# Kernel tuning notes

Measured on AMD Instinct MI355X. Metric: run time of the kernel, lower is better.

Reference implementation:

```python
"""One inference step of a hybrid decoder trunk (DEPTH layers) serving two request groups with the same weights.

Layer (pre-RMSNorm, plain residual adds):
  x = x + 1/2 * SwiGLU_1(RMSNorm(x))                      # macaron half-step FFN before mixing
  h = RMSNorm(x); z = h @ w_in                            # ONE combined input projection
  z -> [q (8x64) | k (2x64) | v (2x64) | u (512) | gv (512)] # columns partitioned among head groups
  head group A: sliding-window (128) GQA with rotary + learned per-head sinks, banded 128-query blocks
  head group B: chunked gMLP spatial gating, chunks of 128: gelu(u) * (tril(W_s) @ RMSNorm(gelu(gv)) + b)
  x = x + w_out @ concat(RMSNorm(A), RMSNorm(B))           # ONE output projection
  x = x + 1/2 * SwiGLU_2(RMSNorm(x))                      # macaron half-step FFN after mixing
Final RMSNorm after the stack.

Inputs:
  x_prompt    (BATCH, SEQ, D_MODEL)            positions 0..SEQ-1
  x_sample    (DEC_BATCH, DEC_SEQ, D_MODEL)    positions PAST_LEN..PAST_LEN+DEC_SEQ-1
  cache_k_win (DEPTH, DEC_BATCH, min(WINDOW,PAST_LEN), N_KV, HEAD_DIM)  rotated keys of the last window positions
  cache_v_win (DEPTH, DEC_BATCH, min(WINDOW,PAST_LEN), N_KV, HEAD_DIM)
  weights (leading DEPTH axis except norm_final)
Outputs (tuple):
  y_prompt          (BATCH, SEQ, D_MODEL)
  y_sample          (DEC_BATCH, DEC_SEQ, D_MODEL)
  new_k_win_prompt  (DEPTH, BATCH, min(WINDOW,SEQ), N_KV, HEAD_DIM)
  new_v_win_prompt  (DEPTH, BATCH, min(WINDOW,SEQ), N_KV, HEAD_DIM)
  new_k_win_sample  (DEPTH, DEC_BATCH, min(WINDOW,PAST_LEN), N_KV, HEAD_DIM)
  new_v_win_sample  (DEPTH, DEC_BATCH, min(WINDOW,PAST_LEN), N_KV, HEAD_DIM)
  new_gv_prompt     (DEPTH, BATCH, CHUNK, G_HEADS, G_DIM)   gMLP v rows of the prompt's last chunk
  new_gv_sample     (DEPTH, DEC_BATCH, DEC_SEQ, G_HEADS, G_DIM)  gMLP v rows of the new chunk opened at PAST_LEN
"""
import jax, jax.numpy as jnp
from jax import lax

D_MODEL = 1024
BATCH = 4
SEQ = 4096
DEPTH = 1
DEC_BATCH = 128
DEC_SEQ = 4
PAST_LEN = 16384

D_MIX = D_MODEL
D_ATTN = D_MIX // 2
D_GMLP = D_MIX - D_ATTN
HEAD_DIM = 64
N_HEADS = D_ATTN // HEAD_DIM
N_KV = 2
GQA = N_HEADS // N_KV
WINDOW = 128
ROPE_THETA = 10000.0
CHUNK = 128
G_DIM = 64
G_HEADS = D_GMLP // G_DIM
D_FF = 2816
EPS = 1e-6
Q_W = N_HEADS * HEAD_DIM
KV_W = N_KV * HEAD_DIM
D_IN = Q_W + 2 * KV_W + 2 * D_GMLP


def _rmsnorm(x, g):
    xf = x.astype(jnp.float32)
    y = xf * lax.rsqrt(jnp.mean(xf * xf, axis=-1, keepdims=True) + EPS)
    return (y * g.astype(jnp.float32)).astype(x.dtype)


def _rope(x, pos):
    inv_freq = ROPE_THETA ** (-jnp.arange(0, HEAD_DIM, 2, dtype=jnp.float32) / HEAD_DIM)
    ang = pos.astype(jnp.float32)[:, None] * inv_freq[None, :]
    c = jnp.cos(ang)[:, None, :]
    s = jnp.sin(ang)[:, None, :]
    xf = x.astype(jnp.float32)
    x1, x2 = xf[..., :HEAD_DIM // 2], xf[..., HEAD_DIM // 2:]
    return jnp.concatenate([x1 * c - x2 * s, x2 * c + x1 * s], axis=-1).astype(x.dtype)


def _ffn_half(x, g, wg, wu, wd):
    h = _rmsnorm(x, g)
    return x + 0.5 * ((jax.nn.silu(h @ wg) * (h @ wu)) @ wd)


def _in_proj(h, w_in, g_v):
    z = h @ w_in
    lead = z.shape[:-1]
    i1 = Q_W
    i2 = i1 + KV_W
    i3 = i2 + KV_W
    i4 = i3 + D_GMLP
    q = z[..., :i1].reshape(*lead, N_HEADS, HEAD_DIM)
    k = z[..., i1:i2].reshape(*lead, N_KV, HEAD_DIM)
    v = z[..., i2:i3].reshape(*lead, N_KV, HEAD_DIM)
    u = jax.nn.gelu(z[..., i3:i4])
    gv = _rmsnorm(jax.nn.gelu(z[..., i4:]), g_v).reshape(*lead, G_HEADS, G_DIM)
    return q, k, v, u, gv


def _sink_attend(q, k, v, valid, sinks):
    s = jnp.einsum('...qkgd,...skd->...kgqs', q, k).astype(jnp.float32) * (HEAD_DIM ** -0.5)
    s = jnp.where(valid, s, -jnp.inf)
    sink = jnp.broadcast_to(sinks.astype(jnp.float32).reshape(N_KV, GQA, 1, 1), s.shape[:-1] + (1,))
    p = jax.nn.softmax(jnp.concatenate([s, sink], axis=-1), axis=-1)[..., :-1]
    return jnp.einsum('...kgqs,...skd->...qkgd', p.astype(v.dtype), v)


def _swa_prompt(q, k, v, sinks):
    B, S = q.shape[:2]
    nb = S // WINDOW
    qb = q.reshape(B, nb, WINDOW, N_KV, GQA, HEAD_DIM)
    kp = jnp.pad(k, ((0, 0), (WINDOW, 0), (0, 0), (0, 0)))
    vp = jnp.pad(v, ((0, 0), (WINDOW, 0), (0, 0), (0, 0)))
    kb = jnp.concatenate([kp[:, :S].reshape(B, nb, WINDOW, N_KV, HEAD_DIM),
                          k.reshape(B, nb, WINDOW, N_KV, HEAD_DIM)], axis=2)
    vb = jnp.concatenate([vp[:, :S].reshape(B, nb, WINDOW, N_KV, HEAD_DIM),
                          v.reshape(B, nb, WINDOW, N_KV, HEAD_DIM)], axis=2)
    qi = jnp.arange(WINDOW)
    sj = jnp.arange(2 * WINDOW)
    n = jnp.arange(nb)
    dist = WINDOW + qi[:, None] - sj[None, :]
    kpos = (n[:, None] - 1) * WINDOW + sj[None, :]
    valid = ((dist >= 0) & (dist < WINDOW))[None] & (kpos >= 0)[:, None, :]
    o = _sink_attend(qb, kb, vb, valid[None, :, None, None], sinks)
    return o.reshape(B, S, Q_W)


def _swa_sample(q, k_all, v_all, kpos, qpos, sinks):
    Bd, T = q.shape[:2]
    qg = q.reshape(Bd, T, N_KV, GQA, HEAD_DIM)
    dist = qpos[:, None] - kpos[None, :]
    valid = (dist >= 0) & (dist < WINDOW)
    o = _sink_attend(qg, k_all, v_all, valid, sinks)
    return o.reshape(Bd, T, Q_W)


def _gmlp(u, gv, ws, b_s):
    B, L = u.shape[:2]
    c = min(L, CHUNK)
    vb = gv.reshape(B, L // c, c, G_HEADS, G_DIM)
    mixed = jnp.einsum('hts,bnshd->bnthd', ws[:, :c, :c], vb) + b_s[:, :c].T[None, None, :, :, None]
    return u * mixed.reshape(B, L, D_GMLP)


def _out_proj(ya, yg, g_a, g_g, w_out):
    return jnp.concatenate([_rmsnorm(ya, g_a), _rmsnorm(yg, g_g)], axis=-1) @ w_out


def setup_inputs(seed: int = 0) -> dict:
    key = jax.random.key(seed)
    ks = jax.random.split(key, 24)
    f32 = jnp.float32
    w_buf = min(WINDOW, PAST_LEN)

    def nrm(k, shape, scale):
        return jax.random.normal(k, shape, f32) * scale

    def gain(k, shape):
        return 1.0 + 0.02 * jax.random.normal(k, shape, f32)

    return {
        "x_prompt": nrm(ks[0], (BATCH, SEQ, D_MODEL), 1.0),
        "x_sample": nrm(ks[1], (DEC_BATCH, DEC_SEQ, D_MODEL), 1.0),
        "cache_k_win": nrm(ks[2], (DEPTH, DEC_BATCH, w_buf, N_KV, HEAD_DIM), 1.0),
        "cache_v_win": nrm(ks[3], (DEPTH, DEC_BATCH, w_buf, N_KV, HEAD_DIM), 1.0),
        "norm_ffn1": gain(ks[4], (DEPTH, D_MODEL)),
        "ffn1_gate": nrm(ks[5], (DEPTH, D_MODEL, D_FF), D_MODEL ** -0.5),
        "ffn1_up": nrm(ks[6], (DEPTH, D_MODEL, D_FF), D_MODEL ** -0.5),
        "ffn1_down": nrm(ks[7], (DEPTH, D_FF, D_MODEL), D_FF ** -0.5),
        "norm_mix": gain(ks[8], (DEPTH, D_MODEL)),
        "w_in": nrm(ks[9], (DEPTH, D_MODEL, D_IN), D_MODEL ** -0.5),
        "attn_sinks": nrm(ks[10], (DEPTH, N_HEADS), 0.5),
        "gmlp_v_norm": gain(ks[11], (DEPTH, D_GMLP)),
        "gmlp_w_s": nrm(ks[12], (DEPTH, G_HEADS, CHUNK, CHUNK), CHUNK ** -0.5),
        "gmlp_b_s": gain(ks[13], (DEPTH, G_HEADS, CHUNK)),
        "norm_attn_out": gain(ks[14], (DEPTH, D_ATTN)),
        "norm_gmlp_out": gain(ks[15], (DEPTH, D_GMLP)),
        "w_out": nrm(ks[16], (DEPTH, D_MIX, D_MODEL), D_MIX ** -0.5),
        "norm_ffn2": gain(ks[17], (DEPTH, D_MODEL)),
        "ffn2_gate": nrm(ks[18], (DEPTH, D_MODEL, D_FF), D_MODEL ** -0.5),
        "ffn2_up": nrm(ks[19], (DEPTH, D_MODEL, D_FF), D_MODEL ** -0.5),
        "ffn2_down": nrm(ks[20], (DEPTH, D_FF, D_MODEL), D_FF ** -0.5),
        "norm_final": gain(ks[21], (D_MODEL,)),
    }


def reference(x_prompt, x_sample, cache_k_win, cache_v_win, norm_ffn1, ffn1_gate, ffn1_up, ffn1_down,
              norm_mix, w_in, attn_sinks, gmlp_v_norm, gmlp_w_s, gmlp_b_s, norm_attn_out, norm_gmlp_out,
              w_out, norm_ffn2, ffn2_gate, ffn2_up, ffn2_down, norm_final):
    S = x_prompt.shape[1]
    T = x_sample.shape[1]
    w_buf = cache_k_win.shape[2]
    pos_p = jnp.arange(S, dtype=jnp.int32)
    pos_s = PAST_LEN + jnp.arange(T, dtype=jnp.int32)
    kpos_s = jnp.concatenate([PAST_LEN - w_buf + jnp.arange(w_buf, dtype=jnp.int32), pos_s])
    tril = jnp.tril(jnp.ones((CHUNK, CHUNK), dtype=bool))

    hp, hs = x_prompt, x_sample
    kwp, vwp, kws, vws, gvp, gvs = [], [], [], [], [], []
    for l in range(DEPTH):
        hp = _ffn_half(hp, norm_ffn1[l], ffn1_gate[l], ffn1_up[l], ffn1_down[l])
        hs = _ffn_half(hs, norm_ffn1[l], ffn1_gate[l], ffn1_up[l], ffn1_down[l])
        ws = jnp.where(tril, gmlp_w_s[l], jnp.zeros((), gmlp_w_s.dtype))

        q, k, v, u, gv = _in_proj(_rmsnorm(hp, norm_mix[l]), w_in[l], gmlp_v_norm[l])
        q = _rope(q, pos_p)
        k = _rope(k, pos_p)
        ya = _swa_prompt(q, k, v, attn_sinks[l])
        yg = _gmlp(u, gv, ws, gmlp_b_s[l])
        hp = hp + _out_proj(ya, yg, norm_attn_out[l], norm_gmlp_out[l], w_out[l])
        kwp.append(k[:, -min(WINDOW, S):])
        vwp.append(v[:, -min(WINDOW, S):])
        gvp.append(gv[:, -CHUNK:])

        q, k, v, u, gv = _in_proj(_rmsnorm(hs, norm_mix[l]), w_in[l], gmlp_v_norm[l])
        q = _rope(q, pos_s)
        k = _rope(k, pos_s)
        k_all = jnp.concatenate([cache_k_win[l].astype(k.dtype), k], axis=1)
        v_all = jnp.concatenate([cache_v_win[l].astype(v.dtype), v], axis=1)
        ya = _swa_sample(q, k_all, v_all, kpos_s, pos_s, attn_sinks[l])
        yg = _gmlp(u, gv, ws, gmlp_b_s[l])
        hs = hs + _out_proj(ya, yg, norm_attn_out[l], norm_gmlp_out[l], w_out[l])
        kws.append(k_all[:, -w_buf:])
        vws.append(v_all[:, -w_buf:])
        gvs.append(gv)

        hp = _ffn_half(hp, norm_ffn2[l], ffn2_gate[l], ffn2_up[l], ffn2_down[l])
        hs = _ffn_half(hs, norm_ffn2[l], ffn2_gate[l], ffn2_up[l], ffn2_down[l])

    y_prompt = _rmsnorm(hp, norm_final)
    y_sample = _rmsnorm(hs, norm_final)
    return (y_prompt, y_sample, jnp.stack(kwp), jnp.stack(vwp), jnp.stack(kws), jnp.stack(vws),
            jnp.stack(gvp), jnp.stack(gvs))
```

## Files before the change

kernel.hip:

```cpp
#include <hip/hip_runtime.h>
#include <cstdio>
#include <cstdint>
#include <cmath>
namespace pg8 {
#define PG8_LAS __attribute__((address_space(3)))
typedef unsigned short bf16_t;
typedef short bf16x8 __attribute__((ext_vector_type(8)));
typedef float f32x4 __attribute__((ext_vector_type(4)));
typedef unsigned u32x4 __attribute__((ext_vector_type(4)));
constexpr int BM = 256, BK = 64, HALF = 128, HTB = HALF * BK * 2  , STAGE_BYTES = 8 * HTB, NXCD = 8, WGM = 8;

__host__ __device__ __forceinline__ int lds_byte(int r, int c) { const int st = (r >> 4) * 2 + (c >> 5), rr = r & 15, cc = c & 31, ob = rr * 64 + cc * 2; return st * 1024 + (ob ^ (((ob >> 9) & 1) << 5)); }
__host__ __device__ __forceinline__ void stage_rc(int b, int& R, int& C) { const int st = b / 1024, sb = b % 1024, swz = sb ^ (((sb >> 9) & 1) << 5); R = (st >> 1) * 16 + swz / 64; C = (st & 1) * 32 + (swz % 64) / 2; }
__host__ __device__ __forceinline__ int perm32(int rho) { const int n = rho >> 4, i = rho & 15; return 8 * (i >> 2) + 4 * n + (i & 3); }

struct Unit { int pm, pn; };
struct Gemm { const bf16_t* A; const bf16_t* Bt; int M, N, K; };

struct StaticOrder {
    int nM, nN, nwg, G, c;
    __host__ __device__ void init(int M, int N, int G_, int c_) { nM = M / BM; nN = N / BM; nwg = nM * nN; G = G_; c = c_; }
    __host__ __device__ bool next(int i, Unit& u) const {
        const long L = (long)i * G + c; if (L >= nwg) return false;
        int wgid = (int)L; { const int q = nwg / NXCD, r = nwg % NXCD, xcd = wgid % NXCD, off = wgid / NXCD; wgid = (xcd < r ? xcd * (q + 1) : r * (q + 1) + (xcd - r) * q) + off; }
        const int nig = WGM * nN, gid = wgid / nig, fm = gid * WGM, gsz = (nM - fm) < WGM ? (nM - fm) : WGM;
        u.pm = fm + ((wgid % nig) % gsz); u.pn = (wgid % nig) / gsz; return true;
    }
    __device__ __forceinline__ void a_ready(const Unit&) const {}
    __device__ __forceinline__ void done(const Unit&) const {}
};

__device__ __forceinline__ unsigned cvt_pk_bf16(float lo, float hi) { unsigned r; asm volatile("v_cvt_pk_bf16_f32 %0, %1, %2" : "=v"(r) : "v"(lo), "v"(hi)); return r; }
typedef float f32x2 __attribute__((ext_vector_type(2)));
constexpr float LOG2E = 1.4426950408889634f;
constexpr float RMS_EPS = 1e-6f;
__device__ __forceinline__ float xsum4(float s) { s += __shfl_xor(s, 16); s += __shfl_xor(s, 32); return s; }
__device__ __forceinline__ float row_rscale16(const float* ss, int row, int fq) {
    const f32x4 v = *(const f32x4*)(ss + (size_t)row * 16 + 4 * fq);
    const float s = xsum4((v[0] + v[1]) + (v[2] + v[3]));
    return __builtin_amdgcn_rsqf(s * (1.0f / 1024.0f) + RMS_EPS);
}
__device__ __forceinline__ float silu_mul(float g, float u) { return g * u * __builtin_amdgcn_rcpf(1.0f + __builtin_amdgcn_exp2f(-LOG2E * g)); }
__device__ __forceinline__ float gelu_tanh(float x) {
    const float t = x * (1.0f + 0.044715f * x * x);
    return x * __builtin_amdgcn_rcpf(1.0f + __builtin_amdgcn_exp2f(-2.0f * 0.7978845608028654f * LOG2E * t));
}
__device__ __forceinline__ u32x4 pack8(const f32x4& a, const f32x4& b) { u32x4 w; w.x = cvt_pk_bf16(a[0], a[1]); w.y = cvt_pk_bf16(a[2], a[3]); w.z = cvt_pk_bf16(b[0], b[1]); w.w = cvt_pk_bf16(b[2], b[3]); return w; }

template <bool SCALED> struct EpiSwiGLU {
    static constexpr bool PERM = true, AFTER_DRAIN = false;
    bf16_t* H; int ldh; const float* ss;
    __device__ __forceinline__ void operator()(const f32x4 (&acc)[2][2][4][2], const Unit& u, int wr, int wc, int fr, int fq) const {
        const int row0 = u.pm * BM + wr * 64 + fr, col0 = u.pn * HALF + wc * 32 + 8 * fq;
        float rsv[2][4];
#pragma unroll
        for (int ai = 0; ai < 2; ++ai)
#pragma unroll
            for (int m = 0; m < 4; ++m) rsv[ai][m] = SCALED ? row_rscale16(ss, row0 + ai * HALF + m * 16, fq) : 1.0f;
#pragma unroll
        for (int ai = 0; ai < 2; ++ai)
#pragma unroll
            for (int m = 0; m < 4; ++m) { const int row = row0 + ai * HALF + m * 16;
                const float rs = rsv[ai][m];
                f32x4 h[2];
#pragma unroll
                for (int n = 0; n < 2; ++n) { const f32x4 g = acc[ai][0][m][n] * rs, v = acc[ai][1][m][n] * rs;
#pragma unroll
                    for (int i = 0; i < 4; ++i) h[n][i] = silu_mul(g[i], v[i]); }
                *(u32x4*)(H + (size_t)row * ldh + col0) = pack8(h[0], h[1]); }
    }
};

template <int RES, bool WX, bool WB> struct EpiRes {
    static constexpr bool PERM = true, AFTER_DRAIN = false;
    const float* res_p; const float* res_s;
    int split_pm; float* X; bf16_t* XB; float* ss; float scale;
    __device__ __forceinline__ float apply4(int row, int col, const f32x4& v) const {
        typedef unsigned u32x2_ __attribute__((ext_vector_type(2)));
        const size_t off = (size_t)row * 1024 + col; f32x4 r;
        if (RES == 0) r = *(const f32x4*)(res_s + off);
        else { const u32x2_ w = *(const u32x2_*)(XB + off); r = (f32x4){__builtin_bit_cast(float, w.x << 16), __builtin_bit_cast(float, w.x & 0xffff0000u), __builtin_bit_cast(float, w.y << 16), __builtin_bit_cast(float, w.y & 0xffff0000u)}; }
        const f32x4 o = r + v * scale;
        if (WX) *(f32x4*)(X + off) = o;
        if (WB) { u32x2_ w; w.x = cvt_pk_bf16(o[0], o[1]); w.y = cvt_pk_bf16(o[2], o[3]); *(u32x2_*)(XB + off) = w; }
        return (o[0] * o[0] + o[1] * o[1]) + (o[2] * o[2] + o[3] * o[3]);
    }
    __device__ __forceinline__ void operator()(const f32x4 (&acc)[2][2][4][2], const Unit& u, int wr, int wc, int fr, int fq) const {
        const int row0 = u.pm * BM + wr * 64 + fr, col0 = u.pn * BM + wc * 32 + 8 * fq;
        const float* rb = (u.pm < split_pm) ? res_p : res_s;
#pragma unroll
        for (int ai = 0; ai < 2; ++ai)
#pragma unroll
            for (int m = 0; m < 4; ++m) { const int row = row0 + ai * HALF + m * 16; const size_t off = (size_t)row * 1024 + col0; float q = 0.f;
#pragma unroll
                for (int bj = 0; bj < 2; ++bj) {
                    f32x4 r0, r1;
                    if (RES == 0) { r0 = *(const f32x4*)(rb + off + bj * HALF); r1 = *(const f32x4*)(rb + off + bj * HALF + 4); }
                    else { const u32x4 w = *(const u32x4*)(XB + off + bj * HALF);
                        r0 = (f32x4){__builtin_bit_cast(float, w.x << 16), __builtin_bit_cast(float, w.x & 0xffff0000u), __builtin_bit_cast(float, w.y << 16), __builtin_bit_cast(float, w.y & 0xffff0000u)};
                        r1 = (f32x4){__builtin_bit_cast(float, w.z << 16), __builtin_bit_cast(float, w.z & 0xffff0000u), __builtin_bit_cast(float, w.w << 16), __builtin_bit_cast(float, w.w & 0xffff0000u)}; }
                    const f32x4 o0 = r0 + acc[ai][bj][m][0] * scale, o1 = r1 + acc[ai][bj][m][1] * scale;
                    q += (o0[0] * o0[0] + o0[1] * o0[1]) + (o0[2] * o0[2] + o0[3] * o0[3]); q += (o1[0] * o1[0] + o1[1] * o1[1]) + (o1[2] * o1[2] + o1[3] * o1[3]);
                    if (WX) { *(f32x4*)(X + off + bj * HALF) = o0; *(f32x4*)(X + off + bj * HALF + 4) = o1; }
                    if (WB) *(u32x4*)(XB + off + bj * HALF) = pack8(o0, o1); }
                q = xsum4(q);
                if (fq == 0) ss[(size_t)row * 16 + u.pn * 4 + wc] = q; }
    }
};

struct EpiInProj {
    static constexpr bool PERM = true, AFTER_DRAIN = false;
    bf16_t* Z; const float* ss1; const float* rope; float* ssv; float* outb; long o_kp, o_ks, d_p, d_s;
    __device__ __forceinline__ void operator()(const f32x4 (&acc)[2][2][4][2], const Unit& u, int wr, int wc, int fr, int fq) const {
        const int row0 = u.pm * BM + wr * 64 + fr, pn = u.pn, cb = pn * BM + wc * 64 + 8 * fq;
        const bool rot = (pn < 2) || (pn == 2 && wc < 2);
        float rsv[2][4];
#pragma unroll
        for (int ai = 0; ai < 2; ++ai)
#pragma unroll
            for (int m = 0; m < 4; ++m) rsv[ai][m] = row_rscale16(ss1, row0 + ai * HALF + m * 16, fq);
#pragma unroll
        for (int ai = 0; ai < 2; ++ai)
#pragma unroll
            for (int m = 0; m < 4; ++m) { const int row = row0 + ai * HALF + m * 16;
                const float rs = rsv[ai][m];
                f32x4 a0 = acc[ai][0][m][0] * rs, a1 = acc[ai][0][m][1] * rs, b0 = acc[ai][1][m][0] * rs, b1 = acc[ai][1][m][1] * rs;
                if (rot) {
                    const int pi = (row < 16384) ? (row & 4095) : (4096 + (row & 3));
                    const float* ct = rope + (size_t)pi * 64 + 8 * fq;
                    const f32x4 c0 = *(const f32x4*)(ct), c1 = *(const f32x4*)(ct + 4), s0 = *(const f32x4*)(ct + 32), s1 = *(const f32x4*)(ct + 36);
                    const f32x4 x0 = a0 * c0 - b0 * s0, x1 = a1 * c1 - b1 * s1, y0 = b0 * c0 + a0 * s0, y1 = b1 * c1 + a1 * s1;
                    a0 = x0; a1 = x1; b0 = y0; b1 = y1;
                    if (pn < 2) { const float qs = 0.125f * LOG2E; a0 = a0 * qs; a1 = a1 * qs; b0 = b0 * qs; b1 = b1 * qs; }
                } else if (pn >= 3) {
#pragma unroll
                    for (int i = 0; i < 4; ++i) { a0[i] = gelu_tanh(a0[i]); a1[i] = gelu_tanh(a1[i]); b0[i] = gelu_tanh(b0[i]); b1[i] = gelu_tanh(b1[i]); }
                    if (pn >= 5) {
                        float q = (a0[0] * a0[0] + a0[1] * a0[1]) + (a0[2] * a0[2] + a0[3] * a0[3]); q += (a1[0] * a1[0] + a1[1] * a1[1]) + (a1[2] * a1[2] + a1[3] * a1[3]);
                        q += (b0[0] * b0[0] + b0[1] * b0[1]) + (b0[2] * b0[2] + b0[3] * b0[3]); q += (b1[0] * b1[0] + b1[1] * b1[1]) + (b1[2] * b1[2] + b1[3] * b1[3]);
                        q = xsum4(q);
                        if (fq == 0) ssv[(size_t)row * 8 + (pn - 5) * 4 + wc] = q; }
                }
                if (pn == 2) {
                    const bool smp = (u.pm >= 64); float* ob = outb + (smp ? o_ks : o_kp) + ((wc >= 2) ? (smp ? d_s : d_p) : 0); const int kvh = wc & 1; bool wr_ = false; size_t o = 0;
                    if (u.pm >= 64) { const int bs = (row - 16384) >> 2, t = row & 3; o = ((size_t)(bs * 128 + 124 + t) * 2 + kvh) * 64 + 8 * fq; wr_ = true; }
                    else if ((u.pm & 15) == 15 && ai == 1) { const int bp = row >> 12, t = (row & 4095) - 3968; o = ((size_t)(bp * 128 + t) * 2 + kvh) * 64 + 8 * fq; wr_ = true; }
                    if (wr_) { *(f32x4*)(ob + o) = a0; *(f32x4*)(ob + o + 4) = a1; *(f32x4*)(ob + o + 32) = b0; *(f32x4*)(ob + o + 36) = b1; }
                }
                bf16_t* zr = Z + (size_t)row * 1792 + cb;
                *(u32x4*)(zr) = pack8(a0, a1); *(u32x4*)(zr + 32) = pack8(b0, b1); }
    }
};
template <class Epi, class Sched, bool ALIGN_EPI = false, bool SP2 = false>
__device__ __forceinline__ void gemm_phase(PG8_LAS unsigned char* lds, const Gemm g, const Sched& S, const Epi& E) {
    const int tid = threadIdx.x, wid = __builtin_amdgcn_readfirstlane(tid >> 6), lane = tid & 63, wr = wid >> 2, wc = wid & 3, fr = lane & 15, fq = lane >> 4;
    const int K = g.K, nt = K / BK;
    unsigned voffA[2], voffB[2];
#pragma unroll
    for (int i = 0; i < 2; ++i) { int R, C; stage_rc(tid * 16 + i * 8192, R, C); const int Rb = Epi::PERM ? ((R & ~31) + perm32(R & 31)) : R;
        voffA[i] = (unsigned)(R * K + C) * 2u; voffB[i] = (unsigned)(Rb * K + C) * 2u; }
    const size_t kstep = (size_t)(BK * 2);
    const size_t hstep = (size_t)HALF * K * 2;
    const size_t tstep = 2 * hstep;
    const unsigned ldsw = (unsigned)wid * 1024u;
    const int aoff = lds_byte(wr * 64 + fr, fq * 8), boff = lds_byte(wc * 32 + fr, fq * 8);
#define PG8_SA(b, h) (((b) * 2 + (h)) * HTB)
#define PG8_SB(b, h) ((4 + (b) * 2 + (h)) * HTB)
#define PG8_STAGE(bufoff, gbase, voff) do { _Pragma("unroll") for (int _i = 0; _i < 2; ++_i) \
        __builtin_amdgcn_global_load_lds((const unsigned*)((const char*)(gbase) + (voff)[_i]), (PG8_LAS unsigned*)(lds + (bufoff) + ldsw + _i * 8192), 16, 0, 0); } while (0)
#define PG8_LDA(dst, b, h) do { _Pragma("unroll") for (int m = 0; m < 4; ++m) _Pragma("unroll") for (int k = 0; k < 2; ++k) dst[m][k] = *(const PG8_LAS bf16x8*)(lds + PG8_SA(b, h) + aoff + m * 2048 + k * 1024); } while (0)
#define PG8_LDB(dst, b, h) do { _Pragma("unroll") for (int n = 0; n < 2; ++n) _Pragma("unroll") for (int k = 0; k < 2; ++k) dst[n][k] = *(const PG8_LAS bf16x8*)(lds + PG8_SB(b, h) + boff + n * 2048 + k * 1024); } while (0)
#define PG8_MMA(ai, bj, At, Bt) do { __builtin_amdgcn_s_setprio(1); _Pragma("unroll") for (int m = 0; m < 4; ++m) _Pragma("unroll") for (int n = 0; n < 2; ++n) _Pragma("unroll") for (int k = 0; k < 2; ++k) \
        acc[ai][bj][m][n] = __builtin_amdgcn_mfma_f32_16x16x32_bf16(Bt[n][k], At[m][k], acc[ai][bj][m][n], 0, 0, 0); __builtin_amdgcn_s_setprio(0); } while (0)
#define PG8_WAIT_V(n) asm volatile("s_waitcnt vmcnt(" #n ")" ::: "memory")
#define PG8_WAIT_L(n) asm volatile("s_waitcnt lgkmcnt(" #n ")" ::: "memory")
#define PG8_BAR __builtin_amdgcn_s_barrier()
#define PG8_SCHED __builtin_amdgcn_sched_barrier(0)
    Unit cur, nxt; int ui = 0;
    if (!S.next(0, cur)) return;
    f32x4 acc[2][2][4][2];
#pragma unroll
    for (int a = 0; a < 2; ++a)
#pragma unroll
        for (int b = 0; b < 2; ++b)
#pragma unroll
            for (int m = 0; m < 4; ++m)
#pragma unroll
                for (int n = 0; n < 2; ++n) acc[a][b][m][n] = (f32x4){0.f, 0.f, 0.f, 0.f};
    bf16x8 At[4][2], B0[2][2], B1[2][2];
    const char* cA = (const char*)g.A + (size_t)cur.pm * tstep; const char* cB = (const char*)g.Bt + (size_t)cur.pn * tstep;
    S.a_ready(cur);
    if constexpr (SP2) {
        PG8_STAGE(PG8_SB(0, 0), cB, voffB); PG8_STAGE(PG8_SB(0, 1), cB + hstep, voffB); PG8_STAGE(PG8_SA(0, 0), cA, voffA); PG8_STAGE(PG8_SA(0, 1), cA + hstep, voffA);
        if (wr == 1) PG8_BAR;
        PG8_WAIT_V(2); PG8_BAR;
        PG8_STAGE(PG8_SB(1, 0), cB + kstep, voffB); PG8_STAGE(PG8_SA(1, 0), cA + kstep, voffA); PG8_STAGE(PG8_SB(1, 1), cB + hstep + kstep, voffB);
        PG8_WAIT_V(6); PG8_BAR;
    } else {
        PG8_STAGE(PG8_SB(0, 0), cB, voffB); PG8_STAGE(PG8_SA(0, 0), cA, voffA); PG8_STAGE(PG8_SB(0, 1), cB + hstep, voffB); PG8_STAGE(PG8_SA(0, 1), cA + hstep, voffA);
        if (wr == 1) PG8_BAR;
        PG8_WAIT_V(4); PG8_BAR;
        PG8_STAGE(PG8_SB(1, 0), cB + kstep, voffB); PG8_STAGE(PG8_SA(1, 0), cA + kstep, voffA); PG8_STAGE(PG8_SB(1, 1), cB + hstep + kstep, voffB);
        PG8_WAIT_V(6); PG8_BAR;
    }
    for (;;) {
        const bool has_next = S.next(ui + 1, nxt);
        const char* nA = has_next ? (const char*)g.A + (size_t)nxt.pm * tstep : cA; const char* nB = has_next ? (const char*)g.Bt + (size_t)nxt.pn * tstep : cB;
        for (int t = 0; t < nt; t += 2) {
            const bool last = (t == nt - 2);
            const char* a1 = cA + (size_t)(t + 1) * kstep;
            const char* a2 = last ? nA : cA + (size_t)(t + 2) * kstep; const char* b2 = last ? nB : cB + (size_t)(t + 2) * kstep;
            const char* a3 = a2 + kstep; const char* b3 = b2 + kstep;
            if (last && has_next) S.a_ready(nxt);
            if constexpr (SP2) {
            PG8_LDB(B0, 0, 0); PG8_LDB(B1, 0, 1); PG8_SCHED; PG8_LDA(At, 0, 0); PG8_STAGE(PG8_SA(1, 1), a1 + hstep, voffA);
            PG8_WAIT_V(8); PG8_WAIT_L(0); PG8_BAR; PG8_MMA(0, 0, At, B0); PG8_MMA(0, 1, At, B1); PG8_BAR; PG8_SCHED;
            PG8_LDA(At, 0, 1); PG8_STAGE(PG8_SB(0, 0), b2, voffB); PG8_STAGE(PG8_SB(0, 1), b2 + hstep, voffB); PG8_STAGE(PG8_SA(0, 0), a2, voffA);
            PG8_WAIT_V(8); PG8_WAIT_L(0); PG8_BAR; PG8_MMA(1, 0, At, B0); PG8_MMA(1, 1, At, B1); PG8_BAR; PG8_SCHED;
            PG8_LDB(B0, 1, 0); PG8_LDB(B1, 1, 1); PG8_SCHED; PG8_LDA(At, 1, 0); PG8_STAGE(PG8_SA(0, 1), a2 + hstep, voffA);
            PG8_WAIT_V(8); PG8_WAIT_L(0); PG8_BAR; PG8_MMA(0, 0, At, B0); PG8_MMA(0, 1, At, B1); PG8_BAR; PG8_SCHED;
            PG8_LDA(At, 1, 1); PG8_STAGE(PG8_SB(1, 0), b3, voffB); PG8_STAGE(PG8_SB(1, 1), b3 + hstep, voffB); PG8_STAGE(PG8_SA(1, 0), a3, voffA);
            PG8_WAIT_V(8); PG8_WAIT_L(0); PG8_BAR; PG8_MMA(1, 0, At, B0); PG8_MMA(1, 1, At, B1); PG8_BAR; PG8_SCHED;
            } else {
            PG8_LDB(B0, 0, 0); PG8_SCHED; PG8_LDA(At, 0, 0); PG8_STAGE(PG8_SA(1, 1), a1 + hstep, voffA);
            PG8_WAIT_L(8); PG8_BAR; PG8_WAIT_L(0); PG8_MMA(0, 0, At, B0); PG8_BAR; PG8_SCHED;
            PG8_LDB(B1, 0, 1); PG8_STAGE(PG8_SB(0, 0), b2, voffB);
            PG8_BAR; PG8_WAIT_L(0); PG8_MMA(0, 1, At, B1); PG8_BAR;
            PG8_LDA(At, 0, 1); PG8_STAGE(PG8_SA(0, 0), a2, voffA);
            PG8_BAR; PG8_WAIT_L(0); PG8_MMA(1, 0, At, B0); PG8_BAR; PG8_SCHED;
            PG8_STAGE(PG8_SB(0, 1), b2 + hstep, voffB);
            PG8_WAIT_V(6); PG8_BAR; PG8_MMA(1, 1, At, B1); PG8_BAR;
            PG8_LDB(B0, 1, 0); PG8_SCHED; PG8_LDA(At, 1, 0); PG8_STAGE(PG8_SA(0, 1), a2 + hstep, voffA);
            PG8_WAIT_L(8); PG8_BAR; PG8_WAIT_L(0); PG8_MMA(0, 0, At, B0); PG8_BAR; PG8_SCHED;
            PG8_LDB(B1, 1, 1); PG8_STAGE(PG8_SB(1, 0), b3, voffB);
            PG8_BAR; PG8_WAIT_L(0); PG8_MMA(0, 1, At, B1); PG8_BAR;
            PG8_LDA(At, 1, 1); PG8_STAGE(PG8_SA(1, 0), a3, voffA);
            PG8_BAR; PG8_WAIT_L(0); PG8_MMA(1, 0, At, B0); PG8_BAR; PG8_SCHED;
            PG8_STAGE(PG8_SB(1, 1), b3 + hstep, voffB);
            PG8_WAIT_V(6); PG8_BAR; PG8_MMA(1, 1, At, B1); PG8_BAR;
            }
        }
        if constexpr (ALIGN_EPI) { if (wr == 0) PG8_BAR; }
#if PROBE == 4
        if constexpr (!Epi::AFTER_DRAIN) { E(acc, cur, wr, wc, fr, fq); asm volatile("" ::: "memory"); }
#endif
        if constexpr (!Epi::AFTER_DRAIN) { E(acc, cur, wr, wc, fr, fq); S.done(cur); }
        if (!has_next) break;
#pragma unroll
        for (int a = 0; a < 2; ++a)
#pragma unroll
            for (int b = 0; b < 2; ++b)
#pragma unroll
                for (int m = 0; m < 4; ++m)
#pragma unroll
                    for (int n = 0; n < 2; ++n) acc[a][b][m][n] = (f32x4){0.f, 0.f, 0.f, 0.f};
        cur = nxt; cA = nA; cB = nB; ++ui;
        if constexpr (ALIGN_EPI) { if (wr == 1) PG8_BAR; }
    }
    PG8_WAIT_V(0);
    if constexpr (!ALIGN_EPI) { if (wr == 0) PG8_BAR; }
    PG8_BAR;
    if constexpr (Epi::AFTER_DRAIN) { E.fused(acc, cur, wr, wc, fr, fq, lds, wid, lane); S.done(cur); }
#undef PG8_SA
#undef PG8_SB
#undef PG8_STAGE
#undef PG8_LDA
#undef PG8_LDB
#undef PG8_MMA
#undef PG8_WAIT_V
#undef PG8_WAIT_L
#undef PG8_BAR
#undef PG8_SCHED
}
}

#ifndef PROBE
#define PROBE 0
#endif
#ifndef PG8_SP2
#define PG8_SP2 true
#endif
#ifndef PG8_ALIGN
#define PG8_ALIGN true
#endif
#ifndef MK_N_LAUNCHES
#define MK_N_LAUNCHES 1
#endif
constexpr int NWAVES = 8;
constexpr int N_PHASES = 9;
constexpr int N_LAUNCHES = MK_N_LAUNCHES;
constexpr int DM = 1024, FF = 2816, NGU = 2 * FF, DIN = 1792;
constexpr int MP = 16384, MS = 512, M = MP + MS;
constexpr int ZQ = 0, ZK = 512, ZV = 640, ZU = 768, ZG = 1280;
constexpr float EPS = 1e-6f, LOG2E_F = 1.4426950408889634f;
constexpr size_t O_Y = 0, O_KP = 17301504, O_VP = 17367040, O_KS = 17432576, O_VS = 19529728, O_GP = 21626880, O_GS = 21889024, O_END = 22151168;
constexpr size_t MiB = 1u << 20;
constexpr size_t WS_CTL = 0, CTL_ZERO_BYTES = 1 * MiB;
constexpr size_t WS_WGU1 = 1 * MiB, WS_WD1 = 12 * MiB, WS_WIN = 18 * MiB, WS_WOUT = 22 * MiB, WS_WGU2 = 24 * MiB, WS_WD2 = 35 * MiB;
constexpr size_t WS_TRIL = 41 * MiB, WS_ROPE = 42 * MiB, WS_SS1 = 44 * MiB, WS_SS2 = 46 * MiB, WS_SS3 = 48 * MiB, WS_SSV = 50 * MiB;
constexpr size_t WS_XB = 52 * MiB;
constexpr size_t WS_H = 86 * MiB;
constexpr size_t WS_Z = WS_H, WS_AO = WS_H + (size_t)M * DIN * 2;
constexpr size_t WS_END = WS_H + (size_t)M * FF * 2;
static_assert(WS_AO + (size_t)M * DM * 2 <= WS_END && WS_END <= 256 * MiB && WS_XB + (size_t)M * DM * 2 <= WS_H, "d_ws map");
static_assert(WS_WGU1 + (size_t)NGU * DM * 2 <= WS_WD1 && WS_WD1 + (size_t)DM * FF * 2 <= WS_WIN && WS_WIN + (size_t)DIN * DM * 2 <= WS_WOUT && WS_WGU2 + (size_t)NGU * DM * 2 <= WS_WD2 && WS_WD2 + (size_t)DM * FF * 2 <= WS_TRIL, "weights map");
static_assert(WS_ROPE + 4100 * 64 * 4 <= WS_SS1 && WS_SS1 + (size_t)M * 64 <= WS_SS2 && WS_SSV + (size_t)M * 32 <= WS_XB, "small tables map");
constexpr int CW_TMO = 0, CW_CODE = 1, CW_BAR = 4096;
constexpr int RING_OFF = 0, PHASE_BYTES = 139264;
constexpr int XCH_OFF = 135168;
constexpr int LDSCTL_OFF = PHASE_BYTES, MISC_OFF = LDSCTL_OFF + 320;
constexpr int LDS_BYTES = 147456;
static_assert(MISC_OFF + 128 <= LDS_BYTES && XCH_OFF + 4096 <= PHASE_BYTES, "LDS map");

#define GAS __attribute__((address_space(1)))
#define LAS __attribute__((address_space(3)))
typedef unsigned short bf16;
typedef unsigned v4u __attribute__((ext_vector_type(4)));
typedef unsigned v2u __attribute__((ext_vector_type(2)));
typedef float f32x4 __attribute__((ext_vector_type(4)));
typedef short bf16x8 __attribute__((ext_vector_type(8)));
typedef short s16x4 __attribute__((ext_vector_type(4)));
typedef GAS unsigned gu32;
typedef GAS unsigned long long gu64;
#define RLX_AGENT __ATOMIC_RELAXED, __HIP_MEMORY_SCOPE_AGENT
#define LDS_WAIT() asm volatile("s_waitcnt lgkmcnt(0)" ::: "memory")
#define VM_WAIT() asm volatile("s_waitcnt vmcnt(0)" ::: "memory")
__device__ __forceinline__ unsigned f2bf(float f) { unsigned u = __builtin_bit_cast(unsigned, f); return (u + 0x7fffu + ((u >> 16) & 1u)) >> 16; }
__device__ __forceinline__ unsigned pk2(float lo, float hi) { return f2bf(lo) | (f2bf(hi) << 16); }
__device__ __forceinline__ float bf_lo(unsigned w) { return __builtin_bit_cast(float, w << 16); }
__device__ __forceinline__ float bf_hi(unsigned w) { return __builtin_bit_cast(float, w & 0xffff0000u); }
__device__ __forceinline__ float xs4(float s) { s += __shfl_xor(s, 16); s += __shfl_xor(s, 32); return s; }
__device__ __forceinline__ float wave_sum(float v) {
#pragma unroll
    for (int o = 1; o < 64; o <<= 1) v += __shfl_xor(v, o);
    return v;
}
#define XB_TMO      128
#define XB_XCNT(j)  (256  + 64 * (j))
#define XB_XSUB(j)  (1280 + 64 * (j))
#define XB_XGEN(j)  (2304 + 64 * (j))
#define XB_TOP      3328
#define XB_TOPGEN   3392
#define XCD_BAR_WORDS 3456
#define XB_SPIN_CAP (1u << 18)

__device__ __forceinline__ unsigned xb_ld(unsigned* p)              { return __hip_atomic_load(p, __ATOMIC_RELAXED, __HIP_MEMORY_SCOPE_AGENT); }
__device__ __forceinline__ unsigned xb_add(unsigned* p, unsigned v) { return __hip_atomic_fetch_add(p, v, __ATOMIC_RELAXED, __HIP_MEMORY_SCOPE_AGENT); }
__device__ __forceinline__ unsigned xb_xcc_id() { return (unsigned)__builtin_amdgcn_s_getreg((3 << 11) | 20) & 0xFu; }
#define XB_SPIN(cond, bar) do { unsigned _sp = 0; while (cond) { __builtin_amdgcn_s_sleep(1); \
    if ((++_sp & 255u) == 0u) { if (xb_ld(&(bar)[XB_TMO])) break; if (_sp > XB_SPIN_CAP) { atomicAdd(&(bar)[XB_TMO], 1u); break; } } } } while (0)

struct XcdBarrier {
    unsigned* bar; unsigned x;
    volatile LAS unsigned* st;
};

__device__ __forceinline__ XcdBarrier xcd_barrier_post(unsigned* bar, volatile LAS unsigned* st) {
    XcdBarrier b; b.bar = bar; b.x = xb_xcc_id(); b.st = st;
    if (threadIdx.x == 0) (void)xb_add(&bar[XB_XCNT(b.x)], 1u);
    return b;
}
__device__ __forceinline__ void xcd_barrier_complete(unsigned* bar, unsigned x, unsigned& nloc, unsigned& nx) {
    const unsigned G = gridDim.x * gridDim.y * gridDim.z;
    unsigned sum, cnt, mine, sp = 0u;
    for (;;) {
        sum = 0u; cnt = 0u; mine = 0u;
#pragma unroll
        for (unsigned j = 0; j < 16; ++j) { const unsigned c = xb_ld(&bar[XB_XCNT(j)]); sum += c; cnt += (c > 0u) ? 1u : 0u; mine = (j == x) ? c : mine; }
        if (sum == G) break;
        __builtin_amdgcn_s_sleep(1);
        if ((++sp & 255u) == 0u) { if (xb_ld(&bar[XB_TMO])) break; if (sp > XB_SPIN_CAP) { atomicAdd(&bar[XB_TMO], 1u); break; } }
    }
    nloc = mine > 0u ? mine : 1u; nx = cnt > 0u ? cnt : 1u;
}

__device__ __forceinline__ void xcd_barrier(const XcdBarrier& b) {
    asm volatile("s_waitcnt vmcnt(0)" ::: "memory");
    __syncthreads();
    if (threadIdx.x == 0) {
        unsigned* bar = b.bar;
        __builtin_amdgcn_s_waitcnt(0);
        unsigned nloc = b.st[0], nx = b.st[1];
        if (nloc == 0u) { xcd_barrier_complete(bar, b.x, nloc, nx); b.st[0] = nloc; b.st[1] = nx; }
        const unsigned old = xb_add(&bar[XB_XSUB(b.x)], 1u);
        const unsigned gen = old / nloc;
        if (old + 1u == (gen + 1u) * nloc) {
            __builtin_amdgcn_fence(__ATOMIC_RELEASE, "agent");
            asm volatile("s_waitcnt vmcnt(0)" ::: "memory");
            const unsigned og = xb_add(&bar[XB_TOP], 1u);
            const unsigned tg = og / nx;
            if (og + 1u == (tg + 1u) * nx) xb_add(&bar[XB_TOPGEN], 1u);
            else XB_SPIN(xb_ld(&bar[XB_TOPGEN]) == tg, bar);
            __builtin_amdgcn_fence(__ATOMIC_ACQUIRE, "agent");
            xb_add(&bar[XB_XGEN(b.x)], 1u);
            asm volatile("s_waitcnt vmcnt(0)" ::: "memory");
        } else {
            XB_SPIN(xb_ld(&bar[XB_XGEN(b.x)]) == gen, bar);
            __builtin_amdgcn_fence(__ATOMIC_ACQUIRE, "agent");
            asm volatile("s_waitcnt vmcnt(0)" ::: "memory");
        }
    }
    __syncthreads();
}


struct Frame {
    LAS unsigned char* lds;
    volatile LAS unsigned* MISC;
    gu32* ctl;
    int tid, lane, wave;
    int vcu, G;
    const float* in[22]; float* out; unsigned char* ws;
};
__constant__ float c_inv_freq[32] = {
    1.000000000e+00f, 7.498942018e-01f, 5.623413324e-01f, 4.216965139e-01f, 3.162277639e-01f, 2.371373773e-01f, 1.778279394e-01f, 1.333521456e-01f,
    1.000000015e-01f, 7.498942316e-02f, 5.623413250e-02f, 4.216964915e-02f, 3.162277490e-02f, 2.371373773e-02f, 1.778279431e-02f, 1.333521400e-02f,
    9.999999776e-03f, 7.498942316e-03f, 5.623413250e-03f, 4.216964822e-03f, 3.162277630e-03f, 2.371373819e-03f, 1.778279431e-03f, 1.333521446e-03f,
    1.000000047e-03f, 7.498941850e-04f, 5.623413017e-04f, 4.216965172e-04f, 3.162277571e-04f, 2.371373703e-04f, 1.778279402e-04f, 1.333521504e-04f };

__device__ __forceinline__ void p0_transpose_item(const float* W, int K, int N, bf16* WT, int mode, const float* gk, LAS float* scr, int item, int lane) {
    const int nblk = N / 32, kb = item / nblk, nb = item % nblk, k0 = 64 * kb, n0 = 32 * nb;
    int rb = n0;
    if (mode == 1) rb = 256 * (n0 >> 7) + (n0 & 127);
    else if (mode == 2) rb = 256 * (n0 >> 7) + 128 + (n0 & 127);
    else if (mode == 3) rb = (n0 & ~0xE0) | (((n0 >> 5) & 1) << 7) | (((n0 >> 6) & 3) << 5);
#pragma unroll 8
    for (int i = 0; i < 32; ++i) { const int kk = 2 * i + (lane >> 5); scr[kk * 33 + (lane & 31)] = W[(size_t)(k0 + kk) * N + n0 + (lane & 31)]; }
    LDS_WAIT(); asm volatile("" ::: "memory");
    const int c = lane & 7;
    float g8[8];
#pragma unroll
    for (int e = 0; e < 8; ++e) g8[e] = gk ? gk[k0 + 8 * c + e] : 1.0f;
#pragma unroll
    for (int j = 0; j < 4; ++j) { const int n = (lane >> 3) + 8 * j; const LAS float* s = scr + (8 * c) * 33 + n;
        v4u o; o.x = pk2(s[0 * 33] * g8[0], s[1 * 33] * g8[1]); o.y = pk2(s[2 * 33] * g8[2], s[3 * 33] * g8[3]); o.z = pk2(s[4 * 33] * g8[4], s[5 * 33] * g8[5]); o.w = pk2(s[6 * 33] * g8[6], s[7 * 33] * g8[7]);
        *(GAS v4u*)(WT + (size_t)(rb + n) * K + k0 + 8 * c) = o; }
    LDS_WAIT(); asm volatile("" ::: "memory");
}
__device__ __forceinline__ void rms_row_to_bf16(int lane, const float* xrow, const float* gain, bf16* orow) {
    const GAS f32x4* xr = (const GAS f32x4*)xrow + lane; const GAS f32x4* gr = (const GAS f32x4*)gain + lane;
    f32x4 v[4]; float s = 0.f;
#pragma unroll
    for (int j = 0; j < 4; ++j) { v[j] = xr[64 * j]; s += (v[j].x * v[j].x + v[j].y * v[j].y) + (v[j].z * v[j].z + v[j].w * v[j].w); }
    const float rs = 1.0f / sqrtf(wave_sum(s) * (1.f / DM) + EPS);
    GAS unsigned long long* o8 = (GAS unsigned long long*)orow + lane;
#pragma unroll
    for (int j = 0; j < 4; ++j) { const f32x4 g = gr[64 * j]; o8[64 * j] = (unsigned long long)pk2(v[j].x * rs * g.x, v[j].y * rs * g.y) | ((unsigned long long)pk2(v[j].z * rs * g.z, v[j].w * rs * g.w) << 32); }
}
__device__ __forceinline__ void sincos_d(float ang, float& sn, float& cs) {
    const double x = (double)ang; const double kd = __builtin_rint(x * 0.63661977236758134308);
    const double r = __builtin_fma(-kd, 6.123233995736766036e-17, __builtin_fma(-kd, 1.5707963267948966192, x)); const double r2 = r * r;
    double ps = -7.6471637318198164759e-13; ps = ps * r2 + 1.6059043836821614599e-10; ps = ps * r2 - 2.5052108385441718775e-08; ps = ps * r2 + 2.7557319223985890653e-06; ps = ps * r2 - 1.9841269841269841270e-04;
    ps = ps * r2 + 8.3333333333333333333e-03; ps = ps * r2 - 1.6666666666666666667e-01; const double s = r + r * r2 * ps;
    double pc = 4.7794773323873852974e-14; pc = pc * r2 - 1.1470745597729724714e-11; pc = pc * r2 + 2.0876756987868098979e-09; pc = pc * r2 - 2.7557319223985890653e-07; pc = pc * r2 + 2.4801587301587301587e-05;
    pc = pc * r2 - 1.3888888888888888889e-03; pc = pc * r2 + 4.1666666666666666667e-02; pc = pc * r2 - 0.5; const double c = 1.0 + r2 * pc;
    const int q = (int)kd & 3;
    const double ss = (q & 1) ? c : s, cc = (q & 1) ? s : c;
    sn = (float)((q & 2) ? -ss : ss); cs = (float)(((q + 1) & 2) ? -cc : cc);
}
__device__ __forceinline__ void p0_prologue(Frame& F) {
    LAS float* scr = (LAS float*)(F.lds + RING_OFF + F.wave * 16384);
    const int gw = F.vcu * NWAVES + F.wave, NGW = F.G * NWAVES;
    bf16* Wgu1 = (bf16*)(F.ws + WS_WGU1); bf16* Wd1 = (bf16*)(F.ws + WS_WD1); bf16* Win = (bf16*)(F.ws + WS_WIN); bf16* Wout = (bf16*)(F.ws + WS_WOUT); bf16* Wgu2 = (bf16*)(F.ws + WS_WGU2); bf16* Wd2 = (bf16*)(F.ws + WS_WD2);
    constexpr int I_GU = (DM / 64) * (FF / 32), I_D = (FF / 64) * (DM / 32), I_IN = (DM / 64) * (DIN / 32), I_OUT = (DM / 64) * (DM / 32);
    constexpr int NITEMS = 4 * I_GU + 2 * I_D + I_IN + I_OUT;
    for (int it = gw; it < NITEMS; it += NGW) {
        int r = it;
        if (r < I_GU) { p0_transpose_item(F.in[5], DM, FF, Wgu1, 1, nullptr, scr, r, F.lane); continue; } r -= I_GU;
        if (r < I_GU) { p0_transpose_item(F.in[6], DM, FF, Wgu1, 2, nullptr, scr, r, F.lane); continue; } r -= I_GU;
        if (r < I_D) { p0_transpose_item(F.in[7], FF, DM, Wd1, 0, nullptr, scr, r, F.lane); continue; } r -= I_D;
        if (r < I_IN) { p0_transpose_item(F.in[9], DM, DIN, Win, 3, F.in[8], scr, r, F.lane); continue; } r -= I_IN;
        if (r < I_OUT) { p0_transpose_item(F.in[16], DM, DM, Wout, 0, nullptr, scr, r, F.lane); continue; } r -= I_OUT;
        if (r < I_GU) { p0_transpose_item(F.in[18], DM, FF, Wgu2, 1, F.in[17], scr, r, F.lane); continue; } r -= I_GU;
        if (r < I_GU) { p0_transpose_item(F.in[19], DM, FF, Wgu2, 2, F.in[17], scr, r, F.lane); continue; } r -= I_GU;
        p0_transpose_item(F.in[20], FF, DM, Wd2, 0, nullptr, scr, r, F.lane);
    }
    bf16* XB = (bf16*)(F.ws + WS_XB);
    for (int m = gw; m < M; m += NGW) { const float* xr = (m < MP) ? F.in[0] + (size_t)m * DM : F.in[1] + (size_t)(m - MP) * DM; rms_row_to_bf16(F.lane, xr, F.in[4], XB + (size_t)m * DM); }
    float* rope = (float*)(F.ws + WS_ROPE);
    const int gt = F.vcu * (NWAVES * 64) + F.tid, NGT = F.G * NWAVES * 64;
    for (int e = gt; e < 4100 * 32; e += NGT) { const int pi = e >> 5, i = e & 31; const int pos = pi < 4096 ? pi : 16384 + (pi - 4096);
        const float ang = (float)pos * c_inv_freq[i]; float sn, cs; sincos_d(ang, sn, cs); rope[pi * 64 + i] = cs; rope[pi * 64 + 32 + i] = sn; }
    bf16* tril = (bf16*)(F.ws + WS_TRIL);
    for (int e = gt; e < 8 * 128 * 128; e += NGT) { const int s = e & 127, t = (e >> 7) & 127; tril[e] = (bf16)f2bf(s <= t ? F.in[12][e] : 0.f); }
}

constexpr int KVS = 160;
constexpr int GVS = 1056;
typedef short v4i16_t __attribute__((ext_vector_type(4)));
__device__ __forceinline__ s16x4 vtr(LAS const unsigned char* p) { return __builtin_bit_cast(s16x4, __builtin_amdgcn_ds_read_tr16_b64_v4i16((LAS v4i16_t*)p)); }
__device__ __forceinline__ unsigned cvtpk(float lo, float hi) { unsigned r; asm volatile("v_cvt_pk_bf16_f32 %0, %1, %2" : "=v"(r) : "v"(lo), "v"(hi)); return r; }
#define MFMA16(a, b, c) __builtin_amdgcn_mfma_f32_16x16x32_bf16((a), (b), (c), 0, 0, 0)
template <int K, class Epi> __device__ __forceinline__ void mini_gemm(LAS unsigned char* lds, const bf16* A, const bf16* Bt, int rowbase, int tile, const Epi& E, int tid, int wave, int lane) {
    constexpr int KW = K / 8, NKS = KW / 32, CH = 4, NCH = (NKS + CH - 1) / CH; static_assert(KW % 32 == 0 && NCH <= 3, "K / 8 must be a multiple of 32");
    const int rt = tile >> 4, ct = tile & 15, g = lane >> 4, fr = lane & 15;
    const bf16* ap = A + (size_t)(rt * 32 + fr) * K + wave * KW + 8 * g;
    const bf16* bp = Bt + (size_t)(ct * 64 + fr) * K + wave * KW + 8 * g;
    f32x4 acc[2][4];
#pragma unroll
    for (int i = 0; i < 2; ++i)
#pragma unroll
        for (int c = 0; c < 4; ++c) acc[i][c] = (f32x4){0.f, 0.f, 0.f, 0.f};
    bf16x8 fa[3][CH][2], fb[3][CH][4];
#define MINI_LOAD(ch) do { _Pragma("unroll") for (int k = 0; k < CH; ++k) if ((ch) * CH + k < NKS) { \
        _Pragma("unroll") for (int i = 0; i < 2; ++i) fa[ch][k][i] = *(const GAS bf16x8*)(ap + (size_t)i * 16 * K + ((ch) * CH + k) * 32); \
        _Pragma("unroll") for (int c = 0; c < 4; ++c) fb[ch][k][c] = *(const GAS bf16x8*)(bp + (size_t)c * 16 * K + ((ch) * CH + k) * 32); } } while (0)
#define MINI_MMA(ch) do { _Pragma("unroll") for (int k = 0; k < CH; ++k) if ((ch) * CH + k < NKS) { \
        _Pragma("unroll") for (int i = 0; i < 2; ++i) _Pragma("unroll") for (int c = 0; c < 4; ++c) acc[i][c] = MFMA16(fb[ch][k][c], fa[ch][k][i], acc[i][c]); } } while (0)
    MINI_LOAD(0); if (NCH > 1) MINI_LOAD(1);
    __builtin_amdgcn_sched_barrier(0);
    MINI_MMA(0);
    if (NCH > 2) { __builtin_amdgcn_sched_barrier(0); MINI_LOAD(2); __builtin_amdgcn_sched_barrier(0); }
    if (NCH > 1) MINI_MMA(1);
    if (NCH > 2) MINI_MMA(2);
#undef MINI_LOAD
#undef MINI_MMA
    LAS f32x4* P = (LAS f32x4*)lds;
#pragma unroll
    for (int i = 0; i < 2; ++i)
#pragma unroll
        for (int c = 0; c < 4; ++c) P[((wave * 2 + i) * 4 + c) * 64 + lane] = acc[i][c];
    __syncthreads();
    const int r = tid >> 4, cg = tid & 15; const int src = (((r >> 4) * 4 + (cg >> 2)) * 64) + (r & 15) + 16 * (cg & 3);
    f32x4 sum = P[src];
#pragma unroll
    for (int w = 1; w < 8; ++w) sum = sum + P[w * 512 + src];
    float q = E.apply4(rowbase + rt * 32 + r, ct * 64 + 4 * cg, sum);
    q += __shfl_xor(q, 1); q += __shfl_xor(q, 2); q += __shfl_xor(q, 4); q += __shfl_xor(q, 8);
    if (cg == 0) E.ss[(size_t)(rowbase + rt * 32 + r) * 16 + ct] = q;
    __syncthreads();
}

template <int NF> __device__ __forceinline__ void attn_core(f32x4 (&o)[4], bf16x8 qf0, bf16x8 qf1, LAS const unsigned char* kp, LAS const unsigned char* vp, int slot0, int slot_lo, int slot_hi, float sink2) {
    f32x4 s[NF];
#pragma unroll
    for (int f = 0; f < NF; ++f) { const bf16x8 k0 = *(const LAS bf16x8*)(kp + f * 16 * KVS), k1 = *(const LAS bf16x8*)(kp + f * 16 * KVS + 64);
        s[f] = MFMA16(k0, qf0, ((f32x4){0.f, 0.f, 0.f, 0.f})); s[f] = MFMA16(k1, qf1, s[f]); }
    float mx = sink2;
#pragma unroll
    for (int f = 0; f < NF; ++f)
#pragma unroll
        for (int r = 0; r < 4; ++r) { const int slot = slot0 + 16 * f + r; const float v = (slot >= slot_lo && slot <= slot_hi) ? s[f][r] : -INFINITY; s[f][r] = v; mx = fmaxf(mx, v); }
    mx = fmaxf(mx, __shfl_xor(mx, 16)); mx = fmaxf(mx, __shfl_xor(mx, 32));
    float l = 0.f;
#pragma unroll
    for (int f = 0; f < NF; ++f)
#pragma unroll
        for (int r = 0; r < 4; ++r) { const float p = __builtin_amdgcn_exp2f(s[f][r] - mx); s[f][r] = p; l += p; }
    l = xs4(l) + __builtin_amdgcn_exp2f(sink2 - mx);
#pragma unroll
    for (int d0 = 0; d0 < 4; ++d0) o[d0] = (f32x4){0.f, 0.f, 0.f, 0.f};
#pragma unroll
    for (int kk = 0; kk < (NF + 1) / 2; ++kk) { const int f0 = 2 * kk, f1 = (2 * kk + 1 < NF) ? 2 * kk + 1 : f0; const bool two = (2 * kk + 1 < NF);
        v4u pw; pw.x = cvtpk(s[f0][0], s[f0][1]); pw.y = cvtpk(s[f0][2], s[f0][3]); pw.z = two ? cvtpk(s[f1][0], s[f1][1]) : 0u; pw.w = two ? cvtpk(s[f1][2], s[f1][3]) : 0u;
        const bf16x8 pb = __builtin_bit_cast(bf16x8, pw);
#pragma unroll
        for (int d0 = 0; d0 < 4; ++d0) { const s16x4 lo = vtr(vp + f0 * 16 * KVS + d0 * 32), hi = vtr(vp + f1 * 16 * KVS + d0 * 32);
            const bf16x8 va = (bf16x8){lo[0], lo[1], lo[2], lo[3], hi[0], hi[1], hi[2], hi[3]};
            o[d0] = MFMA16(va, pb, o[d0]); } }
    const float inv = 1.0f / l;
#pragma unroll
    for (int d0 = 0; d0 < 4; ++d0) o[d0] = o[d0] * inv;
}

__device__ __forceinline__ void p4_attn_unit(Frame& F, int b, int j) {
    const bf16* Z = (const bf16*)(F.ws + WS_Z); bf16* AO = (bf16*)(F.ws + WS_AO);
    LAS unsigned char* Kl = F.lds; LAS unsigned char* Vl = F.lds + 2 * 192 * KVS; LAS float* xch = (LAS float*)(F.lds + XCH_OFF);
    const int lane = F.lane, w = F.wave, g = lane >> 4, ql = lane & 15;
    const int kb0 = 64 * j - 128;
    for (int i = F.tid; i < 192 * 32; i += NWAVES * 64) { const int slot = i >> 5, within = i & 31, pos = kb0 + slot;
        v4u v = (v4u){0u, 0u, 0u, 0u};
        if (pos >= 0) v = *(const GAS v4u*)(Z + (size_t)(b * 4096 + pos) * DIN + ZK + within * 8);
        LAS unsigned char* dst = ((within & 16) ? Vl : Kl) + ((within >> 3) & 1) * (192 * KVS) + slot * KVS + (within & 7) * 16;
        *(LAS v4u*)dst = v; }
    __syncthreads();
    const int kvh = w >> 2; const float sink2 = F.in[10][w] * LOG2E_F;
    LAS const unsigned char* Kb = Kl + kvh * (192 * KVS); LAS const unsigned char* Vb = Vl + kvh * (192 * KVS);
    const int smin = (kb0 < 0) ? -kb0 : 0;
    f32x4 o[4][4];
#pragma unroll
    for (int qf = 0; qf < 4; ++qf) {
        const size_t m = (size_t)b * 4096 + 64 * j + 16 * qf + ql;
        const bf16x8 qf0 = *(const GAS bf16x8*)(Z + m * DIN + ZQ + w * 64 + 8 * g), qf1 = *(const GAS bf16x8*)(Z + m * DIN + ZQ + w * 64 + 32 + 8 * g);
        const int lo = 16 * qf + ql + 1;
        attn_core<9>(o[qf], qf0, qf1, Kb + (16 * qf + ql) * KVS + 16 * g, Vb + (16 * qf + 4 * g + (ql >> 2)) * KVS + 8 * (ql & 3), 16 * qf + 4 * g, lo > smin ? lo : smin, 16 * qf + ql + 128, sink2);
        float q = 0.f;
#pragma unroll
        for (int d0 = 0; d0 < 4; ++d0) q += (o[qf][d0][0] * o[qf][d0][0] + o[qf][d0][1] * o[qf][d0][1]) + (o[qf][d0][2] * o[qf][d0][2] + o[qf][d0][3] * o[qf][d0][3]);
        q = xs4(q);
        if (g == 0) xch[(16 * qf + ql) * 8 + w] = q;
    }
    __syncthreads();
    const float* ga = F.in[14];
#pragma unroll
    for (int qf = 0; qf < 4; ++qf) {
        const f32x4 t0 = *(const LAS f32x4*)(xch + (16 * qf + ql) * 8), t1 = *(const LAS f32x4*)(xch + (16 * qf + ql) * 8 + 4);
        const float tot = ((t0[0] + t0[1]) + (t0[2] + t0[3])) + ((t1[0] + t1[1]) + (t1[2] + t1[3]));
        const float ra = 1.0f / sqrtf(tot * (1.0f / 512.0f) + EPS);
        const size_t m = (size_t)b * 4096 + 64 * j + 16 * qf + ql;
#pragma unroll
        for (int d0 = 0; d0 < 4; ++d0) { const int col = w * 64 + 16 * d0 + 4 * g; const f32x4 gn = *(const GAS f32x4*)(ga + col); const f32x4 v = o[qf][d0] * ra * gn;
            v2u pk; pk.x = cvtpk(v[0], v[1]); pk.y = cvtpk(v[2], v[3]); *(GAS v2u*)(AO + m * DM + col) = pk; }
    }
    __syncthreads();
}

__device__ __forceinline__ void p4_gmlp_unit(Frame& F, int b, int hc) {
    const bf16* Z = (const bf16*)(F.ws + WS_Z); bf16* AO = (bf16*)(F.ws + WS_AO); const float* ssv = (const float*)(F.ws + WS_SSV); const bf16* tril = (const bf16*)(F.ws + WS_TRIL);
    LAS unsigned char* Gl = F.lds; LAS float* xch = (LAS float*)(F.lds + XCH_OFF);
    const int lane = F.lane, w = F.wave, g = lane >> 4, ql = lane & 15;
    const int n = hc >> 1, half = hc & 1, ns = 64 * (half + 1); const size_t m0 = (size_t)b * 4096 + 128 * n;
    {
        const int cc = F.tid & 63; const f32x4 gv0 = *(const GAS f32x4*)(F.in[11] + 8 * cc), gv1 = *(const GAS f32x4*)(F.in[11] + 8 * cc + 4);
        const bool wout = (n == 31 && half == 1); float* ogp = F.out + O_GP;
        for (int sr = w; sr < ns; sr += NWAVES) { const size_t m = m0 + sr;
            const f32x4 p0 = *(const GAS f32x4*)(ssv + m * 8), p1 = *(const GAS f32x4*)(ssv + m * 8 + 4);
            const float rs = 1.0f / sqrtf((((p0[0] + p0[1]) + (p0[2] + p0[3])) + ((p1[0] + p1[1]) + (p1[2] + p1[3]))) * (1.0f / 512.0f) + EPS);
            const v4u raw = *(const GAS v4u*)(Z + m * DIN + ZG + 8 * cc);
            const f32x4 a = (f32x4){bf_lo(raw.x), bf_hi(raw.x), bf_lo(raw.y), bf_hi(raw.y)} * rs * gv0, c = (f32x4){bf_lo(raw.z), bf_hi(raw.z), bf_lo(raw.w), bf_hi(raw.w)} * rs * gv1;
            v4u pk; pk.x = cvtpk(a[0], a[1]); pk.y = cvtpk(a[2], a[3]); pk.z = cvtpk(c[0], c[1]); pk.w = cvtpk(c[2], c[3]);
            *(LAS v4u*)(Gl + sr * GVS + cc * 16) = pk;
            if (wout) { float* op = ogp + ((size_t)b * 128 + sr) * 512 + 8 * cc; *(GAS f32x4*)op = a; *(GAS f32x4*)(op + 4) = c; } }
    }
    __syncthreads();
    f32x4 y[4][4];
#pragma unroll
    for (int tf = 0; tf < 4; ++tf) {
        const int tc = 64 * half + 16 * tf + ql; const size_t mt = m0 + tc;
        const int nfr = 4 * half + tf + 1, npair = (nfr + 1) >> 1;
        f32x4 acc[4];
#pragma unroll
        for (int d0 = 0; d0 < 4; ++d0) acc[d0] = (f32x4){0.f, 0.f, 0.f, 0.f};
        const bf16* wrow = tril + ((size_t)w * 128 + tc) * 128 + 4 * g;
        LAS const unsigned char* gp = Gl + (4 * g + (ql >> 2)) * GVS + (w * 64 + 4 * (ql & 3)) * 2;
        for (int kk = 0; kk < npair; ++kk) { const int f0 = 2 * kk; const bool two = (2 * kk + 1 < nfr); const int f1 = two ? f0 + 1 : f0;
            v2u w0 = *(const GAS v2u*)(wrow + 16 * f0), w1 = *(const GAS v2u*)(wrow + 16 * f1); if (!two) w1 = (v2u){0u, 0u};
            const bf16x8 pb = __builtin_bit_cast(bf16x8, ((v4u){w0.x, w0.y, w1.x, w1.y}));
#pragma unroll
            for (int d0 = 0; d0 < 4; ++d0) { const s16x4 lo = vtr(gp + f0 * 16 * GVS + d0 * 32), hi = vtr(gp + f1 * 16 * GVS + d0 * 32);
                const bf16x8 va = (bf16x8){lo[0], lo[1], lo[2], lo[3], hi[0], hi[1], hi[2], hi[3]};
                acc[d0] = MFMA16(va, pb, acc[d0]); } }
        const float bias = F.in[13][w * 128 + tc]; float q = 0.f;
#pragma unroll
        for (int d0 = 0; d0 < 4; ++d0) { const v2u ur = *(const GAS v2u*)(Z + mt * DIN + ZU + w * 64 + 16 * d0 + 4 * g);
            const f32x4 uu = (f32x4){bf_lo(ur.x), bf_hi(ur.x), bf_lo(ur.y), bf_hi(ur.y)}; const f32x4 v = uu * (acc[d0] + bias); y[tf][d0] = v;
            q += (v[0] * v[0] + v[1] * v[1]) + (v[2] * v[2] + v[3] * v[3]); }
        q = xs4(q);
        if (g == 0) xch[(16 * tf + ql) * 8 + w] = q;
    }
    __syncthreads();
    const float* gg = F.in[15];
#pragma unroll
    for (int tf = 0; tf < 4; ++tf) {
        const f32x4 t0 = *(const LAS f32x4*)(xch + (16 * tf + ql) * 8), t1 = *(const LAS f32x4*)(xch + (16 * tf + ql) * 8 + 4);
        const float tot = ((t0[0] + t0[1]) + (t0[2] + t0[3])) + ((t1[0] + t1[1]) + (t1[2] + t1[3]));
        const float rg = 1.0f / sqrtf(tot * (1.0f / 512.0f) + EPS);
        const size_t mt = m0 + 64 * half + 16 * tf + ql;
#pragma unroll
        for (int d0 = 0; d0 < 4; ++d0) { const int col = w * 64 + 16 * d0 + 4 * g; const f32x4 gn = *(const GAS f32x4*)(gg + col); const f32x4 v = y[tf][d0] * rg * gn;
            v2u pk; pk.x = cvtpk(v[0], v[1]); pk.y = cvtpk(v[2], v[3]); *(GAS v2u*)(AO + mt * DM + 512 + col) = pk; }
    }
    __syncthreads();
}

__device__ __forceinline__ void p4_sample_unit(Frame& F, int b) {
    const bf16* Z = (const bf16*)(F.ws + WS_Z); bf16* AO = (bf16*)(F.ws + WS_AO); const float* ssv = (const float*)(F.ws + WS_SSV);
    LAS unsigned char* Kl = F.lds; LAS unsigned char* Vl = F.lds + 2 * 144 * KVS; LAS float* xch = (LAS float*)(F.lds + XCH_OFF); LAS float* xch2 = xch + 512;
    const int lane = F.lane, w = F.wave, g = lane >> 4, ql = lane & 15, tid = F.tid;
    const float* ck = F.in[2] + (size_t)b * 128 * 128; const float* cv = F.in[3] + (size_t)b * 128 * 128;
    float* oks = F.out + O_KS + (size_t)b * 128 * 128; float* ovs = F.out + O_VS + (size_t)b * 128 * 128;
    for (int i = tid; i < 128 * 32; i += NWAVES * 64) { const int jr = i >> 5, c = i & 31, kvh = c >> 4, d4 = (c & 15) * 4;
        const f32x4 vk = *(const GAS f32x4*)(ck + jr * 128 + c * 4), vv = *(const GAS f32x4*)(cv + jr * 128 + c * 4);
        v2u pk; pk.x = cvtpk(vk[0], vk[1]); pk.y = cvtpk(vk[2], vk[3]); *(LAS v2u*)(Kl + kvh * (144 * KVS) + jr * KVS + d4 * 2) = pk;
        v2u pv; pv.x = cvtpk(vv[0], vv[1]); pv.y = cvtpk(vv[2], vv[3]); *(LAS v2u*)(Vl + kvh * (144 * KVS) + jr * KVS + d4 * 2) = pv;
        if (jr >= 4) { *(GAS f32x4*)(oks + (jr - 4) * 128 + c * 4) = vk; *(GAS f32x4*)(ovs + (jr - 4) * 128 + c * 4) = vv; } }
    if (tid < 128) { const int t = tid >> 5, within = tid & 31;
        const v4u v = *(const GAS v4u*)(Z + (size_t)(MP + 4 * b + t) * DIN + ZK + within * 8);
        LAS unsigned char* dst = ((within & 16) ? Vl : Kl) + ((within >> 3) & 1) * (144 * KVS) + (128 + t) * KVS + (within & 7) * 16; *(LAS v4u*)dst = v; }
    else if (tid < 128 + 384) { const int e = tid - 128, r = e >> 5, within = e & 31;
        LAS unsigned char* dst = ((within & 16) ? Vl : Kl) + ((within >> 3) & 1) * (144 * KVS) + (132 + r) * KVS + (within & 7) * 16; *(LAS v4u*)dst = (v4u){0u, 0u, 0u, 0u}; }
    __syncthreads();
    f32x4 o[4]; const int t_q = ql & 3, hq = ql >> 2;
    if (w < 2) {
        const int h = 4 * w + hq; const size_t m = (size_t)MP + 4 * b + t_q; const float sink2 = F.in[10][h] * LOG2E_F;
        const bf16x8 qf0 = *(const GAS bf16x8*)(Z + m * DIN + ZQ + h * 64 + 8 * g), qf1 = *(const GAS bf16x8*)(Z + m * DIN + ZQ + h * 64 + 32 + 8 * g);
        attn_core<9>(o, qf0, qf1, Kl + w * (144 * KVS) + ql * KVS + 16 * g, Vl + w * (144 * KVS) + (4 * g + (ql >> 2)) * KVS + 8 * (ql & 3), 4 * g, t_q + 1, t_q + 128, sink2);
        float q = 0.f;
#pragma unroll
        for (int d0 = 0; d0 < 4; ++d0) q += (o[d0][0] * o[d0][0] + o[d0][1] * o[d0][1]) + (o[d0][2] * o[d0][2] + o[d0][3] * o[d0][3]);
        q = xs4(q); q += __shfl_xor(q, 4); q += __shfl_xor(q, 8);
        if (lane < 4) xch[lane * 8 + w] = q;
    }
    const int c = tid; float gvn[4], yg[4];
    {
        const float gvc = F.in[11][c]; float* ogs = F.out + O_GS + (size_t)b * 4 * 512;
#pragma unroll
        for (int s = 0; s < 4; ++s) { const size_t m = (size_t)MP + 4 * b + s;
            const f32x4 p0 = *(const GAS f32x4*)(ssv + m * 8), p1 = *(const GAS f32x4*)(ssv + m * 8 + 4);
            const float rs = 1.0f / sqrtf((((p0[0] + p0[1]) + (p0[2] + p0[3])) + ((p1[0] + p1[1]) + (p1[2] + p1[3]))) * (1.0f / 512.0f) + EPS);
            const float raw = __builtin_bit_cast(float, (unsigned)Z[m * DIN + ZG + c] << 16); gvn[s] = raw * rs * gvc; ogs[s * 512 + c] = gvn[s]; }
#pragma unroll
        for (int t = 0; t < 4; ++t) { const size_t m = (size_t)MP + 4 * b + t; float mix = F.in[13][w * 128 + t];
#pragma unroll
            for (int s = 0; s <= t; ++s) mix += F.in[12][((size_t)w * 128 + t) * 128 + s] * gvn[s];
            const float uu = __builtin_bit_cast(float, (unsigned)Z[m * DIN + ZU + c] << 16); yg[t] = uu * mix;
            const float q = wave_sum(yg[t] * yg[t]); if (lane == 0) xch2[t * 8 + w] = q; }
    }
    __syncthreads();
    if (w < 2) {
        const int h = 4 * w + hq; const size_t m = (size_t)MP + 4 * b + t_q;
        const float tot = xch[t_q * 8] + xch[t_q * 8 + 1]; const float ra = 1.0f / sqrtf(tot * (1.0f / 512.0f) + EPS);
#pragma unroll
        for (int d0 = 0; d0 < 4; ++d0) { const int col = h * 64 + 16 * d0 + 4 * g; const f32x4 gn = *(const GAS f32x4*)(F.in[14] + col); const f32x4 v = o[d0] * ra * gn;
            v2u pk; pk.x = cvtpk(v[0], v[1]); pk.y = cvtpk(v[2], v[3]); *(GAS v2u*)(AO + m * DM + col) = pk; }
    }
    {
        const float ggc = F.in[15][c];
#pragma unroll
        for (int t = 0; t < 4; ++t) { const size_t m = (size_t)MP + 4 * b + t; float tot = 0.f;
#pragma unroll
            for (int k = 0; k < 8; ++k) tot += xch2[t * 8 + k];
            const float rg = 1.0f / sqrtf(tot * (1.0f / 512.0f) + EPS); AO[m * DM + 512 + c] = (bf16)f2bf(yg[t] * rg * ggc); }
    }
    __syncthreads();
}

__device__ __forceinline__ void p8_final(Frame& F) {
    const int gw = F.vcu * NWAVES + F.wave, NGW = F.G * NWAVES; const float* ss3 = (const float*)(F.ws + WS_SS3); const GAS f32x4* gr = (const GAS f32x4*)F.in[21] + F.lane;
    f32x4 gn[4];
#pragma unroll
    for (int j = 0; j < 4; ++j) gn[j] = gr[64 * j];
    for (int m = gw; m < M; m += NGW) {
        const f32x4 p0 = *(const GAS f32x4*)(ss3 + (size_t)m * 16), p1 = *(const GAS f32x4*)(ss3 + (size_t)m * 16 + 4), p2 = *(const GAS f32x4*)(ss3 + (size_t)m * 16 + 8), p3 = *(const GAS f32x4*)(ss3 + (size_t)m * 16 + 12);
        const float tot = (((p0[0] + p0[1]) + (p0[2] + p0[3])) + ((p1[0] + p1[1]) + (p1[2] + p1[3]))) + (((p2[0] + p2[1]) + (p2[2] + p2[3])) + ((p3[0] + p3[1]) + (p3[2] + p3[3])));
        const float rs = 1.0f / sqrtf(tot * (1.0f / DM) + EPS);
        GAS f32x4* xr = (GAS f32x4*)(F.out + (size_t)m * DM) + F.lane;
#pragma unroll
        for (int j = 0; j < 4; ++j) xr[64 * j] = xr[64 * j] * rs * gn[j];
    }
}

struct Args { const float* in[22]; float* out; unsigned char* ws; int ph_lo, ph_hi, li, pad; };
__global__ void __launch_bounds__(NWAVES * 64, 2) mk_fwd(Args args) {
    extern __shared__ __attribute__((aligned(16))) unsigned char lds[];
    Frame F;
    F.lds = (LAS unsigned char*)lds;
    F.MISC = (volatile LAS unsigned*)(F.lds + MISC_OFF);
    F.tid = threadIdx.x; F.lane = F.tid & 63; F.wave = __builtin_amdgcn_readfirstlane(F.tid >> 6);
    F.G = gridDim.x; { const int bx = blockIdx.x; F.vcu = (F.G % 8 == 0) ? (bx % 8) * (F.G / 8) + bx / 8 : bx; }
    unsigned char* ws = args.ws; F.ws = ws; F.out = args.out;
    F.ctl = (gu32*)(ws + WS_CTL);
#pragma unroll
    for (int i = 0; i < 22; ++i) F.in[i] = args.in[i];
    for (int u = F.tid; u < (LDS_BYTES - LDSCTL_OFF) / 4; u += NWAVES * 64) ((LAS unsigned*)(F.lds + LDSCTL_OFF))[u] = 0u;
    __syncthreads();
    XcdBarrier bar; bar.bar = (unsigned*)(F.ctl + CW_BAR); bar.x = 0; bar.st = nullptr;
    if (N_LAUNCHES == 1) bar = xcd_barrier_post((unsigned*)(F.ctl + CW_BAR), F.MISC + 8);
#define GRID_BAR() do { if (N_LAUNCHES == 1) xcd_barrier(bar); } while (0)
    const int lo = args.ph_lo, hi = args.ph_hi;
#define IN(k) (lo <= (k) && (k) < hi)
#define BOTH(k) (IN(k) && IN((k) + 1))
    bf16* XB = (bf16*)(ws + WS_XB); bf16* HB = (bf16*)(ws + WS_H); bf16* ZB = (bf16*)(ws + WS_Z); bf16* AO = (bf16*)(ws + WS_AO);
    float* SS1 = (float*)(ws + WS_SS1); float* SS2 = (float*)(ws + WS_SS2); float* SS3 = (float*)(ws + WS_SS3); float* SSV = (float*)(ws + WS_SSV);
    float* X = F.out + O_Y;

    if (IN(0)) { p0_prologue(F);
#if PROBE == 5
        GRID_BAR(); p0_prologue(F);
#endif
        if (BOTH(0)) GRID_BAR(); }
    if (IN(1)) {
        pg8::Gemm g{XB, (const bf16*)(ws + WS_WGU1), M, NGU, DM}; pg8::StaticOrder S; S.init(M, NGU, F.G, (int)blockIdx.x);
        pg8::EpiSwiGLU<false> E{HB, FF, nullptr};
        pg8::gemm_phase<pg8::EpiSwiGLU<false>, pg8::StaticOrder, PG8_ALIGN, PG8_SP2>(F.lds + RING_OFF, g, S, E);
#if PROBE == 1
        GRID_BAR(); pg8::gemm_phase<pg8::EpiSwiGLU<false>, pg8::StaticOrder, PG8_ALIGN, PG8_SP2>(F.lds + RING_OFF, g, S, E);
#endif
        if (BOTH(1)) GRID_BAR();
    }
    if (IN(2)) {
        pg8::Gemm g{HB, (const bf16*)(ws + WS_WD1), MP, DM, FF}; pg8::StaticOrder S; S.init(MP, DM, F.G, (int)blockIdx.x);
        pg8::EpiRes<0, false, true> E{F.in[0], F.in[1] - (size_t)MP * DM, MP / 256, nullptr, XB, SS1, 0.5f};
        pg8::gemm_phase<pg8::EpiRes<0, false, true>, pg8::StaticOrder, PG8_ALIGN, PG8_SP2>(F.lds + RING_OFF, g, S, E);
        for (int t = F.vcu; t < 256; t += F.G) mini_gemm<FF>(F.lds + RING_OFF, HB + (size_t)MP * FF, (const bf16*)(ws + WS_WD1), MP, t, E, F.tid, F.wave, F.lane);
#if PROBE == 2
        GRID_BAR(); pg8::gemm_phase<pg8::EpiRes<0, false, true>, pg8::StaticOrder, PG8_ALIGN, PG8_SP2>(F.lds + RING_OFF, g, S, E);
#endif
#if PROBE == 3
        GRID_BAR(); for (int t = F.vcu; t < 256; t += F.G) mini_gemm<FF>(F.lds + RING_OFF, HB + (size_t)MP * FF, (const bf16*)(ws + WS_WD1), MP, t, E, F.tid, F.wave, F.lane);
#endif
        if (BOTH(2)) GRID_BAR();
    }
    if (IN(3)) {
        pg8::Gemm g{XB, (const bf16*)(ws + WS_WIN), M, DIN, DM}; pg8::StaticOrder S; S.init(M, DIN, F.G, (int)blockIdx.x);
        pg8::EpiInProj E{ZB, SS1, (const float*)(ws + WS_ROPE), SSV, F.out, (long)O_KP, (long)O_KS, (long)(O_VP - O_KP), (long)(O_VS - O_KS)};
        pg8::gemm_phase<pg8::EpiInProj, pg8::StaticOrder, PG8_ALIGN, PG8_SP2>(F.lds + RING_OFF, g, S, E);
#if PROBE == 7
        GRID_BAR(); pg8::gemm_phase<pg8::EpiInProj, pg8::StaticOrder, PG8_ALIGN, PG8_SP2>(F.lds + RING_OFF, g, S, E);
#endif
        if (BOTH(3)) GRID_BAR();
    }
    if (IN(4)) {
        for (int u = F.vcu; u < 128; u += F.G) p4_sample_unit(F, u);
        for (int u = F.vcu; u < 256; u += F.G) p4_attn_unit(F, u >> 6, u & 63);
        for (int u = F.vcu; u < 256; u += F.G) p4_gmlp_unit(F, u >> 6, u & 63);
#if PROBE == 6
        GRID_BAR();
        for (int u = F.vcu; u < 128; u += F.G) p4_sample_unit(F, u);
        for (int u = F.vcu; u < 256; u += F.G) p4_attn_unit(F, u >> 6, u & 63);
        for (int u = F.vcu; u < 256; u += F.G) p4_gmlp_unit(F, u >> 6, u & 63);
#endif
#if PROBE == 8
        GRID_BAR();
        for (int u = F.vcu; u < 256; u += F.G) p4_attn_unit(F, u >> 6, u & 63);
#endif
#if PROBE == 9
        GRID_BAR();
        for (int u = F.vcu; u < 256; u += F.G) p4_gmlp_unit(F, u >> 6, u & 63);
#endif
        if (BOTH(4)) GRID_BAR();
    }
    if (IN(5)) {
        pg8::Gemm g{AO, (const bf16*)(ws + WS_WOUT), MP, DM, DM}; pg8::StaticOrder S; S.init(MP, DM, F.G, (int)blockIdx.x);
        pg8::EpiRes<1, false, true> E{nullptr, nullptr, 1 << 30, nullptr, XB, SS2, 1.0f};
        pg8::gemm_phase<pg8::EpiRes<1, false, true>, pg8::StaticOrder, PG8_ALIGN, PG8_SP2>(F.lds + RING_OFF, g, S, E);
        for (int t = F.vcu; t < 256; t += F.G) mini_gemm<DM>(F.lds + RING_OFF, AO + (size_t)MP * DM, (const bf16*)(ws + WS_WOUT), MP, t, E, F.tid, F.wave, F.lane);
        if (BOTH(5)) GRID_BAR();
    }
    if (IN(6)) {
        pg8::Gemm g{XB, (const bf16*)(ws + WS_WGU2), M, NGU, DM}; pg8::StaticOrder S; S.init(M, NGU, F.G, (int)blockIdx.x);
        pg8::EpiSwiGLU<true> E{HB, FF, SS2};
        pg8::gemm_phase<pg8::EpiSwiGLU<true>, pg8::StaticOrder, PG8_ALIGN, PG8_SP2>(F.lds + RING_OFF, g, S, E);
        if (BOTH(6)) GRID_BAR();
    }
    if (IN(7)) {
        pg8::Gemm g{HB, (const bf16*)(ws + WS_WD2), MP, DM, FF}; pg8::StaticOrder S; S.init(MP, DM, F.G, (int)blockIdx.x);
        pg8::EpiRes<1, true, false> E{nullptr, nullptr, 1 << 30, X, XB, SS3, 0.5f};
        pg8::gemm_phase<pg8::EpiRes<1, true, false>, pg8::StaticOrder, PG8_ALIGN, PG8_SP2>(F.lds + RING_OFF, g, S, E);
        for (int t = F.vcu; t < 256; t += F.G) mini_gemm<FF>(F.lds + RING_OFF, HB + (size_t)MP * FF, (const bf16*)(ws + WS_WD2), MP, t, E, F.tid, F.wave, F.lane);
        if (BOTH(7)) GRID_BAR();
    }
    if (IN(8)) p8_final(F);
#undef IN
#undef BOTH
}

extern "C" void kernel_launch(void* const* d_in, const int* in_sizes, int n_in, void* d_out, int out_size, void* d_ws, size_t ws_size, hipStream_t stream) {
    static int grid = 0;
    if (grid == 0) {
        if (n_in != 22 || in_sizes[0] != MP * DM || out_size != (int)O_END || ws_size < WS_END) { fprintf(stderr, "kernel_launch: unexpected shapes (n_in %d, in0 %d, out %d, ws %zu); nothing launched\n", n_in, n_in > 0 ? in_sizes[0] : -1, out_size, ws_size); grid = -1; return; }
        int dev = 0, cus = 0, per_cu = 0;
        if (hipGetDevice(&dev) != hipSuccess || hipDeviceGetAttribute(&cus, hipDeviceAttributeMultiprocessorCount, dev) != hipSuccess) { fprintf(stderr, "kernel_launch: device query failed\n"); grid = -1; return; }
        if (hipFuncSetAttribute((const void*)mk_fwd, hipFuncAttributeMaxDynamicSharedMemorySize, LDS_BYTES) != hipSuccess) { fprintf(stderr, "kernel_launch: hipFuncSetAttribute failed\n"); grid = -1; return; }
        if (hipOccupancyMaxActiveBlocksPerMultiprocessor(&per_cu, (const void*)mk_fwd, NWAVES * 64, LDS_BYTES) != hipSuccess || per_cu < 1) { fprintf(stderr, "kernel_launch: occupancy query reports %d workgroups per CU\n", per_cu); grid = -1; (void)hipGetLastError(); return; }
        (void)hipGetLastError();
        grid = cus;
    }
    if (grid < 0) return;
    if (hipMemsetAsync((char*)d_ws + WS_CTL, 0, CTL_ZERO_BYTES, stream) != hipSuccess) { fprintf(stderr, "kernel_launch: hipMemsetAsync failed\n"); return; }
    Args a{};
    for (int i = 0; i < 22; ++i) a.in[i] = (const float*)d_in[i];
    a.out = (float*)d_out; a.ws = (unsigned char*)d_ws;
    for (int li = 0; li < N_LAUNCHES; ++li) {
        a.ph_lo = (N_LAUNCHES == 1) ? 0 : li; a.ph_hi = (N_LAUNCHES == 1) ? N_PHASES : li + 1; a.li = li;
        hipLaunchKernelGGL(mk_fwd, dim3(grid), dim3(NWAVES * 64), LDS_BYTES, stream, a);
        const hipError_t le = hipPeekAtLastError();
        if (le != hipSuccess) { fprintf(stderr, "kernel_launch: launch %d failed: %s\n", li, hipGetErrorName(le)); break; }
    }
}
```

Baseline: 793.0 us.

## Restructure mixing phase: prefetch operands, split sample attn/gMLP units, templatize gMLP halves

The attention unit now loads its Q fragments and norm weights into registers before the K/V staging barrier, and stages K/V through a register batch so the global loads are issued together. The gMLP unit becomes templated on the half, preloading its tril weights, u rows and bias into registers, computing per-row RMS scales once into LDS, and batching the gv loads. The decode sample unit is split into separate attention and gMLP work items so 256 units spread over the grid instead of 128. It also switches to rsqf and adds many PROBE-gated timing variants, at the cost of higher register pressure.

```diff
diff --git a/kernel.hip b/kernel.hip
--- a/kernel.hip
+++ b/kernel.hip
@@ -1,4 +1,7 @@
 #include <hip/hip_runtime.h>
+#ifndef PROBE
+#define PROBE 0
+#endif
 #include <cstdio>
 #include <cstdint>
 #include <cmath>
@@ -48,7 +51,7 @@
 __device__ __forceinline__ u32x4 pack8(const f32x4& a, const f32x4& b) { u32x4 w; w.x = cvt_pk_bf16(a[0], a[1]); w.y = cvt_pk_bf16(a[2], a[3]); w.z = cvt_pk_bf16(b[0], b[1]); w.w = cvt_pk_bf16(b[2], b[3]); return w; }
 
 template <bool SCALED> struct EpiSwiGLU {
-    static constexpr bool PERM = true, AFTER_DRAIN = false;
+    static constexpr bool PERM = true, AFTER_DRAIN = false, IS_INPROJ = false, IS_SWIGLU = !SCALED;
     bf16_t* H; int ldh; const float* ss;
     __device__ __forceinline__ void operator()(const f32x4 (&acc)[2][2][4][2], const Unit& u, int wr, int wc, int fr, int fq) const {
         const int row0 = u.pm * BM + wr * 64 + fr, col0 = u.pn * HALF + wc * 32 + 8 * fq;
@@ -72,14 +75,14 @@
 };
 
 template <int RES, bool WX, bool WB> struct EpiRes {
-    static constexpr bool PERM = true, AFTER_DRAIN = false;
+    static constexpr bool PERM = true, AFTER_DRAIN = false, IS_INPROJ = false, IS_SWIGLU = false;
     const float* res_p; const float* res_s;
-    int split_pm; float* X; bf16_t* XB; float* ss; float scale;
+    int split_pm; float* X; bf16_t* XB; float* ss; float scale; const bf16_t* RB;
     __device__ __forceinline__ float apply4(int row, int col, const f32x4& v) const {
         typedef unsigned u32x2_ __attribute__((ext_vector_type(2)));
         const size_t off = (size_t)row * 1024 + col; f32x4 r;
         if (RES == 0) r = *(const f32x4*)(res_s + off);
-        else { const u32x2_ w = *(const u32x2_*)(XB + off); r = (f32x4){__builtin_bit_cast(float, w.x << 16), __builtin_bit_cast(float, w.x & 0xffff0000u), __builtin_bit_cast(float, w.y << 16), __builtin_bit_cast(float, w.y & 0xffff0000u)}; }
+        else { const u32x2_ w = *(const u32x2_*)(RB + off); r = (f32x4){__builtin_bit_cast(float, w.x << 16), __builtin_bit_cast(float, w.x & 0xffff0000u), __builtin_bit_cast(float, w.y << 16), __builtin_bit_cast(float, w.y & 0xffff0000u)}; }
         const f32x4 o = r + v * scale;
         if (WX) *(f32x4*)(X + off) = o;
         if (WB) { u32x2_ w; w.x = cvt_pk_bf16(o[0], o[1]); w.y = cvt_pk_bf16(o[2], o[3]); *(u32x2_*)(XB + off) = w; }
@@ -96,7 +99,7 @@
                 for (int bj = 0; bj < 2; ++bj) {
                     f32x4 r0, r1;
                     if (RES == 0) { r0 = *(const f32x4*)(rb + off + bj * HALF); r1 = *(const f32x4*)(rb + off + bj * HALF + 4); }
-                    else { const u32x4 w = *(const u32x4*)(XB + off + bj * HALF);
+                    else { const u32x4 w = *(const u32x4*)(RB + off + bj * HALF);
                         r0 = (f32x4){__builtin_bit_cast(float, w.x << 16), __builtin_bit_cast(float, w.x & 0xffff0000u), __builtin_bit_cast(float, w.y << 16), __builtin_bit_cast(float, w.y & 0xffff0000u)};
                         r1 = (f32x4){__builtin_bit_cast(float, w.z << 16), __builtin_bit_cast(float, w.z & 0xffff0000u), __builtin_bit_cast(float, w.w << 16), __builtin_bit_cast(float, w.w & 0xffff0000u)}; }
                     const f32x4 o0 = r0 + acc[ai][bj][m][0] * scale, o1 = r1 + acc[ai][bj][m][1] * scale;
@@ -109,7 +112,7 @@
 };
 
 struct EpiInProj {
-    static constexpr bool PERM = true, AFTER_DRAIN = false;
+    static constexpr bool PERM = true, AFTER_DRAIN = false, IS_INPROJ = true, IS_SWIGLU = false;
     bf16_t* Z; const float* ss1; const float* rope; float* ssv; float* outb; long o_kp, o_ks, d_p, d_s;
     __device__ __forceinline__ void operator()(const f32x4 (&acc)[2][2][4][2], const Unit& u, int wr, int wc, int fr, int fq) const {
         const int row0 = u.pm * BM + wr * 64 + fr, pn = u.pn, cb = pn * BM + wc * 64 + 8 * fq;
@@ -244,6 +247,12 @@
 #if PROBE == 4
         if constexpr (!Epi::AFTER_DRAIN) { E(acc, cur, wr, wc, fr, fq); asm volatile("" ::: "memory"); }
 #endif
+#if PROBE == 16
+        if constexpr (Epi::IS_INPROJ) { E(acc, cur, wr, wc, fr, fq); asm volatile("" ::: "memory"); }
+#endif
+#if PROBE == 17
+        if constexpr (Epi::IS_SWIGLU) { E(acc, cur, wr, wc, fr, fq); asm volatile("" ::: "memory"); E(acc, cur, wr, wc, fr, fq); asm volatile("" ::: "memory"); }
+#endif
         if constexpr (!Epi::AFTER_DRAIN) { E(acc, cur, wr, wc, fr, fq); S.done(cur); }
         if (!has_next) break;
 #pragma unroll
@@ -274,9 +283,6 @@
 }
 }
 
-#ifndef PROBE
-#define PROBE 0
-#endif
 #ifndef PG8_SP2
 #define PG8_SP2 true
 #endif
@@ -410,7 +416,7 @@
     gu32* ctl;
     int tid, lane, wave;
     int vcu, G;
-    const float* in[22]; float* out; unsigned char* ws;
+    const float* in[22]; float* out; unsigned char* ws; int pad;
 };
 __constant__ float c_inv_freq[32] = {
     1.000000000e+00f, 7.498942018e-01f, 5.623413324e-01f, 4.216965139e-01f, 3.162277639e-01f, 2.371373773e-01f, 1.778279394e-01f, 1.333521456e-01f,
@@ -568,122 +574,170 @@
     LAS unsigned char* Kl = F.lds; LAS unsigned char* Vl = F.lds + 2 * 192 * KVS; LAS float* xch = (LAS float*)(F.lds + XCH_OFF);
     const int lane = F.lane, w = F.wave, g = lane >> 4, ql = lane & 15;
     const int kb0 = 64 * j - 128;
-    for (int i = F.tid; i < 192 * 32; i += NWAVES * 64) { const int slot = i >> 5, within = i & 31, pos = kb0 + slot;
-        v4u v = (v4u){0u, 0u, 0u, 0u};
-        if (pos >= 0) v = *(const GAS v4u*)(Z + (size_t)(b * 4096 + pos) * DIN + ZK + within * 8);
-        LAS unsigned char* dst = ((within & 16) ? Vl : Kl) + ((within >> 3) & 1) * (192 * KVS) + slot * KVS + (within & 7) * 16;
-        *(LAS v4u*)dst = v; }
-    __syncthreads();
-    const int kvh = w >> 2; const float sink2 = F.in[10][w] * LOG2E_F;
+    bf16x8 qfr[4][2];
+#pragma unroll
+    for (int qf = 0; qf < 4; ++qf) { const size_t m = (size_t)b * 4096 + 64 * j + 16 * qf + ql;
+        qfr[qf][0] = *(const GAS bf16x8*)(Z + m * DIN + ZQ + w * 64 + 8 * g); qfr[qf][1] = *(const GAS bf16x8*)(Z + m * DIN + ZQ + w * 64 + 32 + 8 * g); }
+    const float sink2 = F.in[10][w] * LOG2E_F;
+    {
+        v4u st[12];
+#pragma unroll
+        for (int it = 0; it < 12; ++it) { const int i = F.tid + it * (NWAVES * 64), slot = i >> 5, within = i & 31, pos = kb0 + slot;
+            st[it] = (v4u){0u, 0u, 0u, 0u};
+            if (pos >= 0) st[it] = *(const GAS v4u*)(Z + (size_t)(b * 4096 + pos) * DIN + ZK + within * 8); }
+#pragma unroll
+        for (int it = 0; it < 12; ++it) { const int i = F.tid + it * (NWAVES * 64), slot = i >> 5, within = i & 31;
+            LAS unsigned char* dst = ((within & 16) ? Vl : Kl) + ((within >> 3) & 1) * (192 * KVS) + slot * KVS + (within & 7) * 16;
+            *(LAS v4u*)dst = st[it]; }
+    }
+    __syncthreads();
+    const int kvh = w >> 2;
     LAS const unsigned char* Kb = Kl + kvh * (192 * KVS); LAS const unsigned char* Vb = Vl + kvh * (192 * KVS);
     const int smin = (kb0 < 0) ? -kb0 : 0;
     f32x4 o[4][4];
 #pragma unroll
     for (int qf = 0; qf < 4; ++qf) {
-        const size_t m = (size_t)b * 4096 + 64 * j + 16 * qf + ql;
-        const bf16x8 qf0 = *(const GAS bf16x8*)(Z + m * DIN + ZQ + w * 64 + 8 * g), qf1 = *(const GAS bf16x8*)(Z + m * DIN + ZQ + w * 64 + 32 + 8 * g);
         const int lo = 16 * qf + ql + 1;
-        attn_core<9>(o[qf], qf0, qf1, Kb + (16 * qf + ql) * KVS + 16 * g, Vb + (16 * qf + 4 * g + (ql >> 2)) * KVS + 8 * (ql & 3), 16 * qf + 4 * g, lo > smin ? lo : smin, 16 * qf + ql + 128, sink2);
+        attn_core<9>(o[qf], qfr[qf][0], qfr[qf][1], Kb + (16 * qf + ql) * KVS + 16 * g, Vb + (16 * qf + 4 * g + (ql >> 2)) * KVS + 8 * (ql & 3), 16 * qf + 4 * g, lo > smin ? lo : smin, 16 * qf + ql + 128, sink2);
         float q = 0.f;
 #pragma unroll
         for (int d0 = 0; d0 < 4; ++d0) q += (o[qf][d0][0] * o[qf][d0][0] + o[qf][d0][1] * o[qf][d0][1]) + (o[qf][d0][2] * o[qf][d0][2] + o[qf][d0][3] * o[qf][d0][3]);
         q = xs4(q);
         if (g == 0) xch[(16 * qf + ql) * 8 + w] = q;
     }
-    __syncthreads();
-    const float* ga = F.in[14];
+    const float* ga = F.in[14]; f32x4 gn[4];
+#pragma unroll
+    for (int d0 = 0; d0 < 4; ++d0) gn[d0] = *(const GAS f32x4*)(ga + w * 64 + 16 * d0 + 4 * g);
+    __syncthreads();
 #pragma unroll
     for (int qf = 0; qf < 4; ++qf) {
         const f32x4 t0 = *(const LAS f32x4*)(xch + (16 * qf + ql) * 8), t1 = *(const LAS f32x4*)(xch + (16 * qf + ql) * 8 + 4);
         const float tot = ((t0[0] + t0[1]) + (t0[2] + t0[3])) + ((t1[0] + t1[1]) + (t1[2] + t1[3]));
-        const float ra = 1.0f / sqrtf(tot * (1.0f / 512.0f) + EPS);
+        const float ra = __builtin_amdgcn_rsqf(tot * (1.0f / 512.0f) + EPS);
         const size_t m = (size_t)b * 4096 + 64 * j + 16 * qf + ql;
 #pragma unroll
-        for (int d0 = 0; d0 < 4; ++d0) { const int col = w * 64 + 16 * d0 + 4 * g; const f32x4 gn = *(const GAS f32x4*)(ga + col); const f32x4 v = o[qf][d0] * ra * gn;
+        for (int d0 = 0; d0 < 4; ++d0) { const int col = w * 64 + 16 * d0 + 4 * g; const f32x4 v = o[qf][d0] * ra * gn[d0];
             v2u pk; pk.x = cvtpk(v[0], v[1]); pk.y = cvtpk(v[2], v[3]); *(GAS v2u*)(AO + m * DM + col) = pk; }
     }
     __syncthreads();
 }
 
-__device__ __forceinline__ void p4_gmlp_unit(Frame& F, int b, int hc) {
+template <int HALF, bool STAGE_ONLY = false> __device__ __forceinline__ void p4_gmlp_unit(Frame& F, int b, int n) {
     const bf16* Z = (const bf16*)(F.ws + WS_Z); bf16* AO = (bf16*)(F.ws + WS_AO); const float* ssv = (const float*)(F.ws + WS_SSV); const bf16* tril = (const bf16*)(F.ws + WS_TRIL);
-    LAS unsigned char* Gl = F.lds; LAS float* xch = (LAS float*)(F.lds + XCH_OFF);
+    LAS unsigned char* Gl = F.lds; LAS float* xch = (LAS float*)(F.lds + XCH_OFF); LAS float* rst = xch + 512;
     const int lane = F.lane, w = F.wave, g = lane >> 4, ql = lane & 15;
-    const int n = hc >> 1, half = hc & 1, ns = 64 * (half + 1); const size_t m0 = (size_t)b * 4096 + 128 * n;
+    constexpr int NS = 64 * (HALF + 1); const size_t m0 = (size_t)b * 4096 + 128 * n;
+    v2u wf[4][4][2]; v2u uf[4][4]; float bias[4];
+    if (!STAGE_ONLY)
+#pragma unroll
+    for (int tf = 0; tf < 4; ++tf) { const int tc = 64 * HALF + 16 * tf + ql; constexpr int dummy = 0; (void)dummy;
+        const int nfr = 4 * HALF + tf + 1, npair = (nfr + 1) >> 1;
+        const bf16* wrow = tril + ((size_t)w * 128 + tc) * 128 + 4 * g;
+#pragma unroll
+        for (int kk = 0; kk < 4; ++kk) if (kk < npair) { wf[tf][kk][0] = *(const GAS v2u*)(wrow + 32 * kk); wf[tf][kk][1] = (2 * kk + 1 < nfr) ? *(const GAS v2u*)(wrow + 32 * kk + 16) : (v2u){0u, 0u}; }
+#pragma unroll
+        for (int d0 = 0; d0 < 4; ++d0) uf[tf][d0] = *(const GAS v2u*)(Z + (m0 + tc) * DIN + ZU + w * 64 + 16 * d0 + 4 * g);
+        bias[tf] = F.in[13][w * 128 + tc];
+#if PROBE == 15
+        for (int rr = 0; rr < 3; ++rr) { asm volatile("" ::: "memory");
+#pragma unroll
+        for (int kk = 0; kk < 4; ++kk) if (kk < npair) { v2u t0 = *(const GAS v2u*)(wrow + 32 * kk); v2u t1 = *(const GAS v2u*)(wrow + 32 * kk + 16); asm volatile("" :: "v"(t0), "v"(t1)); }
+#pragma unroll
+        for (int d0 = 0; d0 < 4; ++d0) { v2u t2 = *(const GAS v2u*)(Z + (m0 + tc) * DIN + ZU + w * 64 + 16 * d0 + 4 * g); asm volatile("" :: "v"(t2)); } }
+#endif
+        }
+    if (F.tid < NS) { const size_t m = m0 + F.tid; const f32x4 p0 = *(const GAS f32x4*)(ssv + m * 8), p1 = *(const GAS f32x4*)(ssv + m * 8 + 4);
+        rst[F.tid] = __builtin_amdgcn_rsqf((((p0[0] + p0[1]) + (p0[2] + p0[3])) + ((p1[0] + p1[1]) + (p1[2] + p1[3]))) * (1.0f / 512.0f) + EPS); }
     {
         const int cc = F.tid & 63; const f32x4 gv0 = *(const GAS f32x4*)(F.in[11] + 8 * cc), gv1 = *(const GAS f32x4*)(F.in[11] + 8 * cc + 4);
-        const bool wout = (n == 31 && half == 1); float* ogp = F.out + O_GP;
-        for (int sr = w; sr < ns; sr += NWAVES) { const size_t m = m0 + sr;
-            const f32x4 p0 = *(const GAS f32x4*)(ssv + m * 8), p1 = *(const GAS f32x4*)(ssv + m * 8 + 4);
-            const float rs = 1.0f / sqrtf((((p0[0] + p0[1]) + (p0[2] + p0[3])) + ((p1[0] + p1[1]) + (p1[2] + p1[3]))) * (1.0f / 512.0f) + EPS);
-            const v4u raw = *(const GAS v4u*)(Z + m * DIN + ZG + 8 * cc);
-            const f32x4 a = (f32x4){bf_lo(raw.x), bf_hi(raw.x), bf_lo(raw.y), bf_hi(raw.y)} * rs * gv0, c = (f32x4){bf_lo(raw.z), bf_hi(raw.z), bf_lo(raw.w), bf_hi(raw.w)} * rs * gv1;
+        const bool wout = (n == 31 && HALF == 1); float* ogp = F.out + O_GP;
+        v4u raw[NS / 8];
+#pragma unroll
+        for (int it = 0; it < NS / 8; ++it) raw[it] = *(const GAS v4u*)(Z + (m0 + w + 8 * it) * DIN + ZG + 8 * cc);
+        __syncthreads();
+#pragma unroll
+        for (int it = 0; it < NS / 8; ++it) { const int sr = w + 8 * it; const float rs = rst[sr];
+            const f32x4 a = (f32x4){bf_lo(raw[it].x), bf_hi(raw[it].x), bf_lo(raw[it].y), bf_hi(raw[it].y)} * rs * gv0, c = (f32x4){bf_lo(raw[it].z), bf_hi(raw[it].z), bf_lo(raw[it].w), bf_hi(raw[it].w)} * rs * gv1;
             v4u pk; pk.x = cvtpk(a[0], a[1]); pk.y = cvtpk(a[2], a[3]); pk.z = cvtpk(c[0], c[1]); pk.w = cvtpk(c[2], c[3]);
             *(LAS v4u*)(Gl + sr * GVS + cc * 16) = pk;
             if (wout) { float* op = ogp + ((size_t)b * 128 + sr) * 512 + 8 * cc; *(GAS f32x4*)op = a; *(GAS f32x4*)(op + 4) = c; } }
     }
     __syncthreads();
+    if (STAGE_ONLY) return;
     f32x4 y[4][4];
 #pragma unroll
     for (int tf = 0; tf < 4; ++tf) {
-        const int tc = 64 * half + 16 * tf + ql; const size_t mt = m0 + tc;
-        const int nfr = 4 * half + tf + 1, npair = (nfr + 1) >> 1;
+        const int nfr = 4 * HALF + tf + 1, npair = (nfr + 1) >> 1;
         f32x4 acc[4];
 #pragma unroll
         for (int d0 = 0; d0 < 4; ++d0) acc[d0] = (f32x4){0.f, 0.f, 0.f, 0.f};
-        const bf16* wrow = tril + ((size_t)w * 128 + tc) * 128 + 4 * g;
         LAS const unsigned char* gp = Gl + (4 * g + (ql >> 2)) * GVS + (w * 64 + 4 * (ql & 3)) * 2;
-        for (int kk = 0; kk < npair; ++kk) { const int f0 = 2 * kk; const bool two = (2 * kk + 1 < nfr); const int f1 = two ? f0 + 1 : f0;
-            v2u w0 = *(const GAS v2u*)(wrow + 16 * f0), w1 = *(const GAS v2u*)(wrow + 16 * f1); if (!two) w1 = (v2u){0u, 0u};
-            const bf16x8 pb = __builtin_bit_cast(bf16x8, ((v4u){w0.x, w0.y, w1.x, w1.y}));
+#pragma unroll
+        for (int kk = 0; kk < 4; ++kk) if (kk < npair) { const int f0 = 2 * kk; const int f1 = (2 * kk + 1 < nfr) ? f0 + 1 : f0;
+            const bf16x8 pb = __builtin_bit_cast(bf16x8, ((v4u){wf[tf][kk][0].x, wf[tf][kk][0].y, wf[tf][kk][1].x, wf[tf][kk][1].y}));
 #pragma unroll
             for (int d0 = 0; d0 < 4; ++d0) { const s16x4 lo = vtr(gp + f0 * 16 * GVS + d0 * 32), hi = vtr(gp + f1 * 16 * GVS + d0 * 32);
                 const bf16x8 va = (bf16x8){lo[0], lo[1], lo[2], lo[3], hi[0], hi[1], hi[2], hi[3]};
                 acc[d0] = MFMA16(va, pb, acc[d0]); } }
-        const float bias = F.in[13][w * 128 + tc]; float q = 0.f;
-#pragma unroll
-        for (int d0 = 0; d0 < 4; ++d0) { const v2u ur = *(const GAS v2u*)(Z + mt * DIN + ZU + w * 64 + 16 * d0 + 4 * g);
-            const f32x4 uu = (f32x4){bf_lo(ur.x), bf_hi(ur.x), bf_lo(ur.y), bf_hi(ur.y)}; const f32x4 v = uu * (acc[d0] + bias); y[tf][d0] = v;
+        float q = 0.f;
+#pragma unroll
+        for (int d0 = 0; d0 < 4; ++d0) { const v2u ur = uf[tf][d0];
+            const f32x4 uu = (f32x4){bf_lo(ur.x), bf_hi(ur.x), bf_lo(ur.y), bf_hi(ur.y)}; const f32x4 v = uu * (acc[d0] + bias[tf]); y[tf][d0] = v;
             q += (v[0] * v[0] + v[1] * v[1]) + (v[2] * v[2] + v[3] * v[3]); }
         q = xs4(q);
         if (g == 0) xch[(16 * tf + ql) * 8 + w] = q;
     }
-    __syncthreads();
-    const float* gg = F.in[15];
+    const float* gg = F.in[15]; f32x4 gn[4];
+#pragma unroll
+    for (int d0 = 0; d0 < 4; ++d0) gn[d0] = *(const GAS f32x4*)(gg + w * 64 + 16 * d0 + 4 * g);
+    __syncthreads();
 #pragma unroll
     for (int tf = 0; tf < 4; ++tf) {
         const f32x4 t0 = *(const LAS f32x4*)(xch + (16 * tf + ql) * 8), t1 = *(const LAS f32x4*)(xch + (16 * tf + ql) * 8 + 4);
         const float tot = ((t0[0] + t0[1]) + (t0[2] + t0[3])) + ((t1[0] + t1[1]) + (t1[2] + t1[3]));
-        const float rg = 1.0f / sqrtf(tot * (1.0f / 512.0f) + EPS);
-        const size_t mt = m0 + 64 * half + 16 * tf + ql;
-#pragma unroll
-        for (int d0 = 0; d0 < 4; ++d0) { const int col = w * 64 + 16 * d0 + 4 * g; const f32x4 gn = *(const GAS f32x4*)(gg + col); const f32x4 v = y[tf][d0] * rg * gn;
-            v2u pk; pk.x = cvtpk(v[0], v[1]); pk.y = cvtpk(v[2], v[3]); *(GAS v2u*)(AO + mt * DM + 512 + col) = pk; }
-    }
-    __syncthreads();
-}
-
-__device__ __forceinline__ void p4_sample_unit(Frame& F, int b) {
-    const bf16* Z = (const bf16*)(F.ws + WS_Z); bf16* AO = (bf16*)(F.ws + WS_AO); const float* ssv = (const float*)(F.ws + WS_SSV);
-    LAS unsigned char* Kl = F.lds; LAS unsigned char* Vl = F.lds + 2 * 144 * KVS; LAS float* xch = (LAS float*)(F.lds + XCH_OFF); LAS float* xch2 = xch + 512;
+        const float rg = __builtin_amdgcn_rsqf(tot * (1.0f / 512.0f) + EPS);
+        const size_t mt = m0 + 64 * HALF + 16 * tf + ql;
+#pragma unroll
+        for (int d0 = 0; d0 < 4; ++d0) { const int col = w * 64 + 16 * d0 + 4 * g; const f32x4 v = y[tf][d0] * rg * gn[d0];
+            v2u pk; pk.x = cvtpk(v[0], v[1]); pk.y = cvtpk(v[2], v[3]); *(GAS v2u*)(AO + mt * DM + 512 + col) = pk;
+#if PROBE == 14
+            asm volatile("" ::: "memory"); *(GAS v2u*)(AO + mt * DM + 512 + col) = pk; asm volatile("" ::: "memory"); *(GAS v2u*)(AO + mt * DM + 512 + col) = pk; asm volatile("" ::: "memory"); *(GAS v2u*)(AO + mt * DM + 512 + col) = pk;
+#endif
+            }
+    }
+    __syncthreads();
+}
+
+__device__ __forceinline__ void p4_sample_attn(Frame& F, int b) {
+    const bf16* Z = (const bf16*)(F.ws + WS_Z); bf16* AO = (bf16*)(F.ws + WS_AO);
+    LAS unsigned char* Kl = F.lds; LAS unsigned char* Vl = F.lds + 2 * 144 * KVS; LAS float* xch = (LAS float*)(F.lds + XCH_OFF);
     const int lane = F.lane, w = F.wave, g = lane >> 4, ql = lane & 15, tid = F.tid;
     const float* ck = F.in[2] + (size_t)b * 128 * 128; const float* cv = F.in[3] + (size_t)b * 128 * 128;
     float* oks = F.out + O_KS + (size_t)b * 128 * 128; float* ovs = F.out + O_VS + (size_t)b * 128 * 128;
-    for (int i = tid; i < 128 * 32; i += NWAVES * 64) { const int jr = i >> 5, c = i & 31, kvh = c >> 4, d4 = (c & 15) * 4;
-        const f32x4 vk = *(const GAS f32x4*)(ck + jr * 128 + c * 4), vv = *(const GAS f32x4*)(cv + jr * 128 + c * 4);
-        v2u pk; pk.x = cvtpk(vk[0], vk[1]); pk.y = cvtpk(vk[2], vk[3]); *(LAS v2u*)(Kl + kvh * (144 * KVS) + jr * KVS + d4 * 2) = pk;
-        v2u pv; pv.x = cvtpk(vv[0], vv[1]); pv.y = cvtpk(vv[2], vv[3]); *(LAS v2u*)(Vl + kvh * (144 * KVS) + jr * KVS + d4 * 2) = pv;
-        if (jr >= 4) { *(GAS f32x4*)(oks + (jr - 4) * 128 + c * 4) = vk; *(GAS f32x4*)(ovs + (jr - 4) * 128 + c * 4) = vv; } }
-    if (tid < 128) { const int t = tid >> 5, within = tid & 31;
-        const v4u v = *(const GAS v4u*)(Z + (size_t)(MP + 4 * b + t) * DIN + ZK + within * 8);
-        LAS unsigned char* dst = ((within & 16) ? Vl : Kl) + ((within >> 3) & 1) * (144 * KVS) + (128 + t) * KVS + (within & 7) * 16; *(LAS v4u*)dst = v; }
-    else if (tid < 128 + 384) { const int e = tid - 128, r = e >> 5, within = e & 31;
-        LAS unsigned char* dst = ((within & 16) ? Vl : Kl) + ((within >> 3) & 1) * (144 * KVS) + (132 + r) * KVS + (within & 7) * 16; *(LAS v4u*)dst = (v4u){0u, 0u, 0u, 0u}; }
-    __syncthreads();
-    f32x4 o[4]; const int t_q = ql & 3, hq = ql >> 2;
+    const int t_q = ql & 3, hq = ql >> 2;
+    bf16x8 qf0 = (bf16x8){0, 0, 0, 0, 0, 0, 0, 0}, qf1 = qf0; float sink2 = 0.f; f32x4 gn[4];
+    if (w < 2) { const int h = 4 * w + hq; const size_t m = (size_t)MP + 4 * b + t_q; sink2 = F.in[10][h] * LOG2E_F;
+        qf0 = *(const GAS bf16x8*)(Z + m * DIN + ZQ + h * 64 + 8 * g); qf1 = *(const GAS bf16x8*)(Z + m * DIN + ZQ + h * 64 + 32 + 8 * g);
+#pragma unroll
+        for (int d0 = 0; d0 < 4; ++d0) gn[d0] = *(const GAS f32x4*)(F.in[14] + h * 64 + 16 * d0 + 4 * g); }
+    {
+        f32x4 vk[8], vv[8];
+#pragma unroll
+        for (int it = 0; it < 8; ++it) { const int i = tid + it * (NWAVES * 64); vk[it] = *(const GAS f32x4*)(ck + i * 4); vv[it] = *(const GAS f32x4*)(cv + i * 4); }
+        if (tid < 128) { const int t = tid >> 5, within = tid & 31;
+            const v4u v = *(const GAS v4u*)(Z + (size_t)(MP + 4 * b + t) * DIN + ZK + within * 8);
+            LAS unsigned char* dst = ((within & 16) ? Vl : Kl) + ((within >> 3) & 1) * (144 * KVS) + (128 + t) * KVS + (within & 7) * 16; *(LAS v4u*)dst = v; }
+        else if (tid < 128 + 384) { const int e = tid - 128, r = e >> 5, within = e & 31;
+            LAS unsigned char* dst = ((within & 16) ? Vl : Kl) + ((within >> 3) & 1) * (144 * KVS) + (132 + r) * KVS + (within & 7) * 16; *(LAS v4u*)dst = (v4u){0u, 0u, 0u, 0u}; }
+#pragma unroll
+        for (int it = 0; it < 8; ++it) { const int i = tid + it * (NWAVES * 64), jr = i >> 5, c = i & 31, kvh = c >> 4, d4 = (c & 15) * 4;
+            v2u pk; pk.x = cvtpk(vk[it][0], vk[it][1]); pk.y = cvtpk(vk[it][2], vk[it][3]); *(LAS v2u*)(Kl + kvh * (144 * KVS) + jr * KVS + d4 * 2) = pk;
+            v2u pv; pv.x = cvtpk(vv[it][0], vv[it][1]); pv.y = cvtpk(vv[it][2], vv[it][3]); *(LAS v2u*)(Vl + kvh * (144 * KVS) + jr * KVS + d4 * 2) = pv;
+            if (jr >= 4) { *(GAS f32x4*)(oks + (jr - 4) * 128 + c * 4) = vk[it]; *(GAS f32x4*)(ovs + (jr - 4) * 128 + c * 4) = vv[it]; } }
+    }
+    __syncthreads();
+    f32x4 o[4];
     if (w < 2) {
-        const int h = 4 * w + hq; const size_t m = (size_t)MP + 4 * b + t_q; const float sink2 = F.in[10][h] * LOG2E_F;
-        const bf16x8 qf0 = *(const GAS bf16x8*)(Z + m * DIN + ZQ + h * 64 + 8 * g), qf1 = *(const GAS bf16x8*)(Z + m * DIN + ZQ + h * 64 + 32 + 8 * g);
         attn_core<9>(o, qf0, qf1, Kl + w * (144 * KVS) + ql * KVS + 16 * g, Vl + w * (144 * KVS) + (4 * g + (ql >> 2)) * KVS + 8 * (ql & 3), 4 * g, t_q + 1, t_q + 128, sink2);
         float q = 0.f;
 #pragma unroll
@@ -691,37 +745,41 @@
         q = xs4(q); q += __shfl_xor(q, 4); q += __shfl_xor(q, 8);
         if (lane < 4) xch[lane * 8 + w] = q;
     }
-    const int c = tid; float gvn[4], yg[4];
-    {
-        const float gvc = F.in[11][c]; float* ogs = F.out + O_GS + (size_t)b * 4 * 512;
-#pragma unroll
-        for (int s = 0; s < 4; ++s) { const size_t m = (size_t)MP + 4 * b + s;
-            const f32x4 p0 = *(const GAS f32x4*)(ssv + m * 8), p1 = *(const GAS f32x4*)(ssv + m * 8 + 4);
-            const float rs = 1.0f / sqrtf((((p0[0] + p0[1]) + (p0[2] + p0[3])) + ((p1[0] + p1[1]) + (p1[2] + p1[3]))) * (1.0f / 512.0f) + EPS);
-            const float raw = __builtin_bit_cast(float, (unsigned)Z[m * DIN + ZG + c] << 16); gvn[s] = raw * rs * gvc; ogs[s * 512 + c] = gvn[s]; }
-#pragma unroll
-        for (int t = 0; t < 4; ++t) { const size_t m = (size_t)MP + 4 * b + t; float mix = F.in[13][w * 128 + t];
-#pragma unroll
-            for (int s = 0; s <= t; ++s) mix += F.in[12][((size_t)w * 128 + t) * 128 + s] * gvn[s];
-            const float uu = __builtin_bit_cast(float, (unsigned)Z[m * DIN + ZU + c] << 16); yg[t] = uu * mix;
-            const float q = wave_sum(yg[t] * yg[t]); if (lane == 0) xch2[t * 8 + w] = q; }
-    }
     __syncthreads();
     if (w < 2) {
         const int h = 4 * w + hq; const size_t m = (size_t)MP + 4 * b + t_q;
-        const float tot = xch[t_q * 8] + xch[t_q * 8 + 1]; const float ra = 1.0f / sqrtf(tot * (1.0f / 512.0f) + EPS);
-#pragma unroll
-        for (int d0 = 0; d0 < 4; ++d0) { const int col = h * 64 + 16 * d0 + 4 * g; const f32x4 gn = *(const GAS f32x4*)(F.in[14] + col); const f32x4 v = o[d0] * ra * gn;
+        const float tot = xch[t_q * 8] + xch[t_q * 8 + 1]; const float ra = __builtin_amdgcn_rsqf(tot * (1.0f / 512.0f) + EPS);
+#pragma unroll
+        for (int d0 = 0; d0 < 4; ++d0) { const int col = h * 64 + 16 * d0 + 4 * g; const f32x4 v = o[d0] * ra * gn[d0];
             v2u pk; pk.x = cvtpk(v[0], v[1]); pk.y = cvtpk(v[2], v[3]); *(GAS v2u*)(AO + m * DM + col) = pk; }
     }
-    {
-        const float ggc = F.in[15][c];
-#pragma unroll
-        for (int t = 0; t < 4; ++t) { const size_t m = (size_t)MP + 4 * b + t; float tot = 0.f;
-#pragma unroll
-            for (int k = 0; k < 8; ++k) tot += xch2[t * 8 + k];
-            const float rg = 1.0f / sqrtf(tot * (1.0f / 512.0f) + EPS); AO[m * DM + 512 + c] = (bf16)f2bf(yg[t] * rg * ggc); }
-    }
+    __syncthreads();
+}
+__device__ __forceinline__ void p4_sample_gmlp(Frame& F, int b) {
+    const bf16* Z = (const bf16*)(F.ws + WS_Z); bf16* AO = (bf16*)(F.ws + WS_AO); const float* ssv = (const float*)(F.ws + WS_SSV);
+    LAS float* xch2 = (LAS float*)(F.lds + XCH_OFF) + 512;
+    const int lane = F.lane, w = F.wave, c = F.tid; const size_t mb = (size_t)MP + 4 * b;
+    float gvn[4], yg[4], uu[4], raw[4], bs[4], wm[4][4]; f32x4 p0[4], p1[4];
+    const float gvc = F.in[11][c], ggc = F.in[15][c]; float* ogs = F.out + O_GS + (size_t)b * 4 * 512;
+#pragma unroll
+    for (int s = 0; s < 4; ++s) { p0[s] = *(const GAS f32x4*)(ssv + (mb + s) * 8); p1[s] = *(const GAS f32x4*)(ssv + (mb + s) * 8 + 4);
+        raw[s] = __builtin_bit_cast(float, (unsigned)Z[(mb + s) * DIN + ZG + c] << 16); uu[s] = __builtin_bit_cast(float, (unsigned)Z[(mb + s) * DIN + ZU + c] << 16); bs[s] = F.in[13][w * 128 + s];
+#pragma unroll
+        for (int k = 0; k <= s; ++k) wm[s][k] = F.in[12][((size_t)w * 128 + s) * 128 + k]; }
+#pragma unroll
+    for (int s = 0; s < 4; ++s) { const float rs = __builtin_amdgcn_rsqf((((p0[s][0] + p0[s][1]) + (p0[s][2] + p0[s][3])) + ((p1[s][0] + p1[s][1]) + (p1[s][2] + p1[s][3]))) * (1.0f / 512.0f) + EPS);
+        gvn[s] = raw[s] * rs * gvc; ogs[s * 512 + c] = gvn[s]; }
+#pragma unroll
+    for (int t = 0; t < 4; ++t) { float mix = bs[t];
+#pragma unroll
+        for (int s = 0; s <= t; ++s) mix += wm[t][s] * gvn[s];
+        yg[t] = uu[t] * mix; const float q = wave_sum(yg[t] * yg[t]); if (lane == 0) xch2[t * 8 + w] = q; }
+    __syncthreads();
+#pragma unroll
+    for (int t = 0; t < 4; ++t) { float tot = 0.f;
+#pragma unroll
+        for (int k = 0; k < 8; ++k) tot += xch2[t * 8 + k];
+        const float rg = __builtin_amdgcn_rsqf(tot * (1.0f / 512.0f) + EPS); AO[(mb + t) * DM + 512 + c] = (bf16)f2bf(yg[t] * rg * ggc); }
     __syncthreads();
 }
 
@@ -748,7 +806,7 @@
     F.MISC = (volatile LAS unsigned*)(F.lds + MISC_OFF);
     F.tid = threadIdx.x; F.lane = F.tid & 63; F.wave = __builtin_amdgcn_readfirstlane(F.tid >> 6);
     F.G = gridDim.x; { const int bx = blockIdx.x; F.vcu = (F.G % 8 == 0) ? (bx % 8) * (F.G / 8) + bx / 8 : bx; }
-    unsigned char* ws = args.ws; F.ws = ws; F.out = args.out;
+    unsigned char* ws = args.ws; F.ws = ws; F.out = args.out; F.pad = args.pad;
     F.ctl = (gu32*)(ws + WS_CTL);
 #pragma unroll
     for (int i = 0; i < 22; ++i) F.in[i] = args.in[i];
@@ -780,7 +838,7 @@
     }
     if (IN(2)) {
         pg8::Gemm g{HB, (const bf16*)(ws + WS_WD1), MP, DM, FF}; pg8::StaticOrder S; S.init(MP, DM, F.G, (int)blockIdx.x);
-        pg8::EpiRes<0, false, true> E{F.in[0], F.in[1] - (size_t)MP * DM, MP / 256, nullptr, XB, SS1, 0.5f};
+        pg8::EpiRes<0, false, true> E{F.in[0], F.in[1] - (size_t)MP * DM, MP / 256, nullptr, XB, SS1, 0.5f, nullptr};
         pg8::gemm_phase<pg8::EpiRes<0, false, true>, pg8::StaticOrder, PG8_ALIGN, PG8_SP2>(F.lds + RING_OFF, g, S, E);
         for (int t = F.vcu; t < 256; t += F.G) mini_gemm<FF>(F.lds + RING_OFF, HB + (size_t)MP * FF, (const bf16*)(ws + WS_WD1), MP, t, E, F.tid, F.wave, F.lane);
 #if PROBE == 2
@@ -801,14 +859,23 @@
         if (BOTH(3)) GRID_BAR();
     }
     if (IN(4)) {
-        for (int u = F.vcu; u < 128; u += F.G) p4_sample_unit(F, u);
+        for (int u = F.vcu; u < 256; u += F.G) { if (u < 128) p4_sample_attn(F, u); else p4_sample_gmlp(F, u - 128); }
+#if PROBE == 10
+        for (int rep = 0; rep < 2 + args.pad; ++rep)
+#endif
         for (int u = F.vcu; u < 256; u += F.G) p4_attn_unit(F, u >> 6, u & 63);
-        for (int u = F.vcu; u < 256; u += F.G) p4_gmlp_unit(F, u >> 6, u & 63);
+#if PROBE == 11
+        for (int rep = 0; rep < 2 + args.pad; ++rep)
+#endif
+#if PROBE == 12
+        for (int u = F.vcu; u < 256; u += F.G) { if (u & 1) p4_gmlp_unit<1, true>(F, u >> 6, (u & 63) >> 1); else p4_gmlp_unit<0, true>(F, u >> 6, (u & 63) >> 1); }
+#endif
+        for (int u = F.vcu; u < 256; u += F.G) { if (u & 1) p4_gmlp_unit<1>(F, u >> 6, (u & 63) >> 1); else p4_gmlp_unit<0>(F, u >> 6, (u & 63) >> 1); }
 #if PROBE == 6
         GRID_BAR();
-        for (int u = F.vcu; u < 128; u += F.G) p4_sample_unit(F, u);
+        for (int u = F.vcu; u < 256; u += F.G) { if (u < 128) p4_sample_attn(F, u); else p4_sample_gmlp(F, u - 128); }
         for (int u = F.vcu; u < 256; u += F.G) p4_attn_unit(F, u >> 6, u & 63);
-        for (int u = F.vcu; u < 256; u += F.G) p4_gmlp_unit(F, u >> 6, u & 63);
+        for (int u = F.vcu; u < 256; u += F.G) { if (u & 1) p4_gmlp_unit<1>(F, u >> 6, (u & 63) >> 1); else p4_gmlp_unit<0>(F, u >> 6, (u & 63) >> 1); }
 #endif
 #if PROBE == 8
         GRID_BAR();
@@ -816,13 +883,21 @@
 #endif
 #if PROBE == 9
         GRID_BAR();
-        for (int u = F.vcu; u < 256; u += F.G) p4_gmlp_unit(F, u >> 6, u & 63);
+        for (int u = F.vcu; u < 256; u += F.G) { if (u & 1) p4_gmlp_unit<1>(F, u >> 6, (u & 63) >> 1); else p4_gmlp_unit<0>(F, u >> 6, (u & 63) >> 1); }
 #endif
         if (BOTH(4)) GRID_BAR();
     }
     if (IN(5)) {
         pg8::Gemm g{AO, (const bf16*)(ws + WS_WOUT), MP, DM, DM}; pg8::StaticOrder S; S.init(MP, DM, F.G, (int)blockIdx.x);
-        pg8::EpiRes<1, false, true> E{nullptr, nullptr, 1 << 30, nullptr, XB, SS2, 1.0f};
+        pg8::EpiRes<1, false, true> E{nullptr, nullptr, 1 << 30, nullptr, XB, SS2, 1.0f, XB};
+#if PROBE == 20
+        { pg8::EpiRes<1, false, true> E2{nullptr, nullptr, 1 << 30, nullptr, (bf16*)(ws + 180 * MiB), (float*)(ws + 220 * MiB), 1.0f, XB};
+          pg8::gemm_phase<pg8::EpiRes<1, false, true>, pg8::StaticOrder, PG8_ALIGN, PG8_SP2>(F.lds + RING_OFF, g, S, E2); GRID_BAR(); }
+#endif
+#if PROBE == 21
+        { pg8::EpiRes<1, false, true> E2{nullptr, nullptr, 1 << 30, nullptr, (bf16*)(ws + 180 * MiB), (float*)(ws + 220 * MiB), 1.0f, XB};
+          for (int t = F.vcu; t < 256; t += F.G) mini_gemm<DM>(F.lds + RING_OFF, AO + (size_t)MP * DM, (const bf16*)(ws + WS_WOUT), MP, t, E2, F.tid, F.wave, F.lane); GRID_BAR(); }
+#endif
         pg8::gemm_phase<pg8::EpiRes<1, false, true>, pg8::StaticOrder, PG8_ALIGN, PG8_SP2>(F.lds + RING_OFF, g, S, E);
         for (int t = F.vcu; t < 256; t += F.G) mini_gemm<DM>(F.lds + RING_OFF, AO + (size_t)MP * DM, (const bf16*)(ws + WS_WOUT), MP, t, E, F.tid, F.wave, F.lane);
         if (BOTH(5)) GRID_BAR();
@@ -831,15 +906,27 @@
         pg8::Gemm g{XB, (const bf16*)(ws + WS_WGU2), M, NGU, DM}; pg8::StaticOrder S; S.init(M, NGU, F.G, (int)blockIdx.x);
         pg8::EpiSwiGLU<true> E{HB, FF, SS2};
         pg8::gemm_phase<pg8::EpiSwiGLU<true>, pg8::StaticOrder, PG8_ALIGN, PG8_SP2>(F.lds + RING_OFF, g, S, E);
+#if PROBE == 22
+        GRID_BAR(); pg8::gemm_phase<pg8::EpiSwiGLU<true>, pg8::StaticOrder, PG8_ALIGN, PG8_SP2>(F.lds + RING_OFF, g, S, E);
+#endif
         if (BOTH(6)) GRID_BAR();
     }
     if (IN(7)) {
         pg8::Gemm g{HB, (const bf16*)(ws + WS_WD2), MP, DM, FF}; pg8::StaticOrder S; S.init(MP, DM, F.G, (int)blockIdx.x);
-        pg8::EpiRes<1, true, false> E{nullptr, nullptr, 1 << 30, X, XB, SS3, 0.5f};
+        pg8::EpiRes<1, true, false> E{nullptr, nullptr, 1 << 30, X, XB, SS3, 0.5f, XB};
         pg8::gemm_phase<pg8::EpiRes<1, true, false>, pg8::StaticOrder, PG8_ALIGN, PG8_SP2>(F.lds + RING_OFF, g, S, E);
         for (int t = F.vcu; t < 256; t += F.G) mini_gemm<FF>(F.lds + RING_OFF, HB + (size_t)MP * FF, (const bf16*)(ws + WS_WD2), MP, t, E, F.tid, F.wave, F.lane);
+#if PROBE == 18
+        GRID_BAR(); pg8::gemm_phase<pg8::EpiRes<1, true, false>, pg8::StaticOrder, PG8_ALIGN, PG8_SP2>(F.lds + RING_OFF, g, S, E);
+#endif
+#if PROBE == 19
+        GRID_BAR(); for (int t = F.vcu; t < 256; t += F.G) mini_gemm<FF>(F.lds + RING_OFF, HB + (size_t)MP * FF, (const bf16*)(ws + WS_WD2), MP, t, E, F.tid, F.wave, F.lane);
+#endif
         if (BOTH(7)) GRID_BAR();
     }
+#if PROBE == 23
+    GRID_BAR(); GRID_BAR(); GRID_BAR(); GRID_BAR();
+#endif
     if (IN(8)) p8_final(F);
 #undef IN
 #undef BOTH
```

Measured after the change: 783.5 us. Within noise of the previous version (-1.2%).
